# Kernel tuning notes

Hardware: AMD Instinct MI355X
Metric: run time of the kernel (lower is better)

The kernel has to match this reference:

```python
"""Hybrid autoregressive decoder trunk (Hymba-style parallel head groups).

Each of DEPTH layers:
  h = RMSNorm(x)
  one combined input projection h @ w_in, columns partitioned among three head groups:
    A) Mamba-2 SSD (grouped B/C, causal depthwise conv on x/B/C, chunked scan, SiLU gate + gated RMSNorm)
    B) sliding-window (128) grouped-query softmax attention with learned per-head sinks and a
       T5 relative-position bias table shared by all layers, computed in banded 128-query blocks
    C) GLA linear attention with low-rank data-dependent forget gate (chunked), per-head RMSNorm + swish gate
  x = x + concat(A, B, C) @ w_out
  h = RMSNorm(x); x = x + (silu(causal_dwconv3(h @ w_gate)) * (h @ w_up)) @ w_down
Final RMSNorm.
Input x: (BATCH, SEQ, D_MODEL) float32. Output: (BATCH, SEQ, D_MODEL).
"""
import math
import jax
import jax.numpy as jnp
from jax import lax
import numpy as np

D_MODEL = 4096
BATCH = 2
SEQ = 8192
DEPTH = 2

EPS = 1e-6
SSD_W = 2048
SSD_HEAD_DIM = 64
SSD_HEADS = SSD_W // SSD_HEAD_DIM
SSD_GROUPS = 8
SSD_STATE = 128
SSD_CONV = 4
SSD_CHUNK = 128
SSD_CONV_DIM = SSD_W + 2 * SSD_GROUPS * SSD_STATE
SWA_W = 1024
SWA_HEAD_DIM = 64
SWA_HEADS = SWA_W // SWA_HEAD_DIM
SWA_KV_HEADS = 4
WINDOW = 128
REL_BUCKETS = 32
REL_MAX_DIST = 128
GLA_W = 1024
GLA_HEADS = 4
GLA_DV = GLA_W // GLA_HEADS
GLA_DK = GLA_DV // 2
GLA_K_TOT = GLA_HEADS * GLA_DK
GLA_RANK = 16
GLA_TAU = 16.0
GLA_CHUNK = 64
D_MIX = SSD_W + SWA_W + GLA_W
D_FF = 11008
FFN_CONV = 3
SPLIT_SIZES = (SSD_W, SSD_CONV_DIM, SSD_HEADS,
               SWA_W, SWA_KV_HEADS * SWA_HEAD_DIM, SWA_KV_HEADS * SWA_HEAD_DIM,
               GLA_K_TOT, GLA_K_TOT, GLA_W, GLA_W, GLA_RANK)
D_IN = sum(SPLIT_SIZES)


def rmsnorm(x, w):
    xf = x.astype(jnp.float32)
    y = xf * lax.rsqrt(jnp.mean(xf * xf, axis=-1, keepdims=True) + EPS)
    return (y * w.astype(jnp.float32)).astype(x.dtype)


def causal_dwconv(x, w, b):
    K = w.shape[0]
    S = x.shape[1]
    xp = jnp.pad(x, ((0, 0), (K - 1, 0), (0, 0)))
    y = b
    for i in range(K):
        y = y + xp[:, i:i + S] * w[i]
    return y


def t5_bucket(dist):
    max_exact = REL_BUCKETS // 2
    d = jnp.maximum(dist.astype(jnp.float32), 1.0)
    large = max_exact + (jnp.log(d / max_exact) / math.log(REL_MAX_DIST / max_exact)
                         * (REL_BUCKETS - max_exact)).astype(jnp.int32)
    large = jnp.minimum(large, REL_BUCKETS - 1)
    return jnp.where(dist < max_exact, dist, large)


def t5_window_bias(rel_bias):
    qi = jnp.arange(WINDOW)[:, None]
    kj = jnp.arange(2 * WINDOW)[None, :]
    dist = jnp.clip(qi + WINDOW - kj, 0, WINDOW - 1)
    b = rel_bias[t5_bucket(dist)]
    b = jnp.transpose(b, (2, 0, 1))
    return b.reshape(SWA_KV_HEADS, SWA_HEADS // SWA_KV_HEADS, WINDOW, 2 * WINDOW).astype(jnp.float32)


def ssd_chunked(x, dt, A, Bm, Cm):
    b, s, h, p = x.shape
    g, n = Bm.shape[2], Bm.shape[3]
    r = h // g
    L = SSD_CHUNK
    c = s // L
    xd = (x * dt[..., None]).reshape(b, c, L, g, r, p)
    a_cs = jnp.cumsum((dt * A).reshape(b, c, L, g, r), axis=2)
    Bc = Bm.reshape(b, c, L, g, n)
    Cc = Cm.reshape(b, c, L, g, n)
    tril = jnp.tril(jnp.ones((L, L), bool))
    seg = a_cs[:, :, :, None] - a_cs[:, :, None, :]
    decay = jnp.exp(jnp.where(tril[:, :, None, None], seg, -jnp.inf))
    cb = jnp.einsum('bclgn,bcsgn->bclsg', Cc, Bc)
    y_diag = jnp.einsum('bclsgr,bcsgrp->bclgrp', cb[..., None] * decay, xd)
    decay_to_end = jnp.exp(a_cs[:, :, -1:] - a_cs)
    states = jnp.einsum('bcsgn,bcsgrp->bcgrpn', Bc, xd * decay_to_end[..., None])
    chunk_decay = jnp.exp(a_cs[:, :, -1])

    def step(hs, inp):
        st, dec = inp
        return hs * dec[..., None, None] + st, hs

    h0 = jnp.zeros((b, g, r, p, n), jnp.float32)
    _, prev = lax.scan(step, h0, (jnp.moveaxis(states, 1, 0), jnp.moveaxis(chunk_decay, 1, 0)))
    prev = jnp.moveaxis(prev, 0, 1)
    y_off = jnp.einsum('bclgn,bcgrpn->bclgrp', Cc, prev) * jnp.exp(a_cs)[..., None]
    return (y_diag + y_off).reshape(b, s, h, p)


def ssd_mixer(z, xbc, dt_raw, conv_w, conv_b, dt_bias, a_log, d_skip, norm_w):
    Bsz, S, _ = z.shape
    f32 = jnp.float32
    xbc = jax.nn.silu(causal_dwconv(xbc, conv_w, conv_b))
    xs, Bm, Cm = jnp.split(xbc, [SSD_W, SSD_W + SSD_GROUPS * SSD_STATE], axis=-1)
    xs = xs.astype(f32).reshape(Bsz, S, SSD_HEADS, SSD_HEAD_DIM)
    Bm = Bm.astype(f32).reshape(Bsz, S, SSD_GROUPS, SSD_STATE)
    Cm = Cm.astype(f32).reshape(Bsz, S, SSD_GROUPS, SSD_STATE)
    dt = jax.nn.softplus(dt_raw.astype(f32) + dt_bias.astype(f32))
    A = -jnp.exp(a_log.astype(f32))
    y = ssd_chunked(xs, dt, A, Bm, Cm) + xs * d_skip.astype(f32)[:, None]
    y = y.reshape(Bsz, S, SSD_W) * jax.nn.silu(z.astype(f32))
    yg = y.reshape(Bsz, S, SSD_GROUPS, SSD_W // SSD_GROUPS)
    yg = yg * lax.rsqrt(jnp.mean(yg * yg, axis=-1, keepdims=True) + EPS)
    return (yg.reshape(Bsz, S, SSD_W) * norm_w.astype(f32)).astype(z.dtype)


def swa_mixer(q, k, v, sinks, bias, norm_w):
    Bsz, S, _ = q.shape
    W = WINDOW
    nb = S // W
    G = SWA_HEADS // SWA_KV_HEADS
    f32 = jnp.float32
    qb = q.reshape(Bsz, nb, W, SWA_KV_HEADS, G, SWA_HEAD_DIM)
    k = k.reshape(Bsz, S, SWA_KV_HEADS, SWA_HEAD_DIM)
    v = v.reshape(Bsz, S, SWA_KV_HEADS, SWA_HEAD_DIM)

    def band(t):
        prev = jnp.pad(t, ((0, 0), (W, 0), (0, 0), (0, 0)))[:, :S]
        shp = (Bsz, nb, W, SWA_KV_HEADS, SWA_HEAD_DIM)
        return jnp.concatenate([prev.reshape(shp), t.reshape(shp)], axis=2)

    kb, vb = band(k), band(v)
    s = jnp.einsum('bnqhgd,bnkhd->bnhgqk', qb, kb).astype(f32) * (SWA_HEAD_DIM ** -0.5) + bias
    qi = jnp.arange(W)[:, None]
    kj = jnp.arange(2 * W)[None, :]
    dist = qi + W - kj
    valid = (dist >= 0) & (dist < W)
    valid_blk = jnp.where((jnp.arange(nb) == 0)[:, None, None], valid & (kj >= W), valid)
    s = jnp.where(valid_blk[None, :, None, None], s, -jnp.inf)
    sk = sinks.astype(f32).reshape(SWA_KV_HEADS, G)[None, None, :, :, None, None]
    m = jnp.maximum(jnp.max(s, axis=-1, keepdims=True), sk)
    p = jnp.exp(s - m)
    p = p / (jnp.sum(p, axis=-1, keepdims=True) + jnp.exp(sk - m))
    o = jnp.einsum('bnhgqk,bnkhd->bnqhgd', p.astype(v.dtype), vb).reshape(Bsz, S, SWA_W)
    return rmsnorm(o, norm_w)


def gla_mixer(q, k, v, g_out, g_lr, w_gate, b_gate, norm_w):
    Bsz, S, _ = q.shape
    L = GLA_CHUNK
    c = S // L
    f32 = jnp.float32
    log_a = jax.nn.log_sigmoid(g_lr.astype(f32) @ w_gate.astype(f32) + b_gate.astype(f32)) / GLA_TAU
    shp_k = (Bsz, c, L, GLA_HEADS, GLA_DK)
    q = q.astype(f32).reshape(shp_k) * (GLA_DK ** -0.5)
    k = k.astype(f32).reshape(shp_k)
    v = v.astype(f32).reshape(Bsz, c, L, GLA_HEADS, GLA_DV)
    b_cum = jnp.cumsum(log_a.reshape(shp_k), axis=2)
    q_dec = q * jnp.exp(b_cum)
    k_inv = k * jnp.exp(-b_cum)
    causal = jnp.tril(jnp.ones((L, L), bool))
    att = jnp.where(causal, jnp.einsum('bclhk,bcshk->bchls', q_dec, k_inv), 0.0)
    o = jnp.einsum('bchls,bcshv->bclhv', att, v)
    k_end = k * jnp.exp(b_cum[:, :, -1:] - b_cum)
    states = jnp.einsum('bcshk,bcshv->bchkv', k_end, v)
    decay = jnp.exp(b_cum[:, :, -1])

    def step(st_c, inp):
        st, dec = inp
        return st_c * dec[..., None] + st, st_c

    s0 = jnp.zeros((Bsz, GLA_HEADS, GLA_DK, GLA_DV), f32)
    _, prev = lax.scan(step, s0, (jnp.moveaxis(states, 1, 0), jnp.moveaxis(decay, 1, 0)))
    prev = jnp.moveaxis(prev, 0, 1)
    o = o + jnp.einsum('bclhk,bchkv->bclhv', q_dec, prev)
    o = o.reshape(Bsz, S, GLA_HEADS, GLA_DV)
    o = o * lax.rsqrt(jnp.mean(o * o, axis=-1, keepdims=True) + EPS) * norm_w.astype(f32)
    o = o.reshape(Bsz, S, GLA_W) * jax.nn.silu(g_out.astype(f32))
    return o.astype(g_out.dtype)


def setup_inputs(seed: int = 0) -> dict:
    key = jax.random.key(seed)
    ks = jax.random.split(key, 24)
    f32 = jnp.float32
    Ld = DEPTH

    def nrm(k, shape, scale):
        return jax.random.normal(k, shape, f32) * scale

    def gain(k, shape):
        return 1.0 + 0.02 * jax.random.normal(k, shape, f32)

    dt0 = jnp.exp(jax.random.uniform(ks[5], (Ld, SSD_HEADS), f32, math.log(1e-3), math.log(1e-1)))
    dt_bias = dt0 + jnp.log(-jnp.expm1(-dt0))
    a_log = jnp.log(jax.random.uniform(ks[6], (Ld, SSD_HEADS), f32, 1.0, 16.0))
    return {
        "x": nrm(ks[0], (BATCH, SEQ, D_MODEL), 1.0),
        "attn_norm": gain(ks[1], (Ld, D_MODEL)),
        "w_in": nrm(ks[2], (Ld, D_MODEL, D_IN), D_MODEL ** -0.5),
        "ssd_conv_w": nrm(ks[3], (Ld, SSD_CONV, SSD_CONV_DIM), SSD_CONV ** -0.5),
        "ssd_conv_b": nrm(ks[4], (Ld, SSD_CONV_DIM), 0.02),
        "ssd_dt_bias": dt_bias,
        "ssd_a_log": a_log,
        "ssd_d": 1.0 + 0.1 * jax.random.normal(ks[7], (Ld, SSD_HEADS), f32),
        "ssd_norm": gain(ks[8], (Ld, SSD_W)),
        "swa_sinks": nrm(ks[9], (Ld, SWA_HEADS), 1.0),
        "swa_norm": gain(ks[10], (Ld, SWA_W)),
        "gla_w_gate": nrm(ks[11], (Ld, GLA_RANK, GLA_K_TOT), GLA_RANK ** -0.5),
        "gla_b_gate": nrm(ks[12], (Ld, GLA_K_TOT), 0.5),
        "gla_norm": gain(ks[13], (Ld, GLA_DV)),
        "w_out": nrm(ks[14], (Ld, D_MIX, D_MODEL), D_MIX ** -0.5),
        "ffn_norm": gain(ks[15], (Ld, D_MODEL)),
        "w_gate": nrm(ks[16], (Ld, D_MODEL, D_FF), D_MODEL ** -0.5),
        "w_up": nrm(ks[17], (Ld, D_MODEL, D_FF), D_MODEL ** -0.5),
        "ffn_conv_w": nrm(ks[18], (Ld, FFN_CONV, D_FF), FFN_CONV ** -0.5),
        "ffn_conv_b": nrm(ks[19], (Ld, D_FF), 0.02),
        "w_down": nrm(ks[20], (Ld, D_FF, D_MODEL), D_FF ** -0.5),
        "rel_bias": nrm(ks[21], (REL_BUCKETS, SWA_HEADS), 0.5),
        "final_norm": gain(ks[22], (D_MODEL,)),
    }


def reference(x, attn_norm, w_in, ssd_conv_w, ssd_conv_b, ssd_dt_bias, ssd_a_log, ssd_d, ssd_norm,
              swa_sinks, swa_norm, gla_w_gate, gla_b_gate, gla_norm, w_out, ffn_norm, w_gate, w_up,
              ffn_conv_w, ffn_conv_b, w_down, rel_bias, final_norm):
    bias = t5_window_bias(rel_bias)
    split_at = [int(i) for i in np.cumsum(SPLIT_SIZES)[:-1]]
    for l in range(DEPTH):
        h = rmsnorm(x, attn_norm[l])
        proj = h @ w_in[l]
        (z, xbc, dt_raw, sq, sk, sv, gq, gk, gv, gg, glr) = jnp.split(proj, split_at, axis=-1)
        y_a = ssd_mixer(z, xbc, dt_raw, ssd_conv_w[l], ssd_conv_b[l], ssd_dt_bias[l],
                        ssd_a_log[l], ssd_d[l], ssd_norm[l])
        y_b = swa_mixer(sq, sk, sv, swa_sinks[l], bias, swa_norm[l])
        y_c = gla_mixer(gq, gk, gv, gg, glr, gla_w_gate[l], gla_b_gate[l], gla_norm[l])
        x = x + jnp.concatenate([y_a, y_b, y_c], axis=-1) @ w_out[l]
        h = rmsnorm(x, ffn_norm[l])
        gate = causal_dwconv(h @ w_gate[l], ffn_conv_w[l], ffn_conv_b[l])
        x = x + (jax.nn.silu(gate) * (h @ w_up[l])) @ w_down[l]
    return rmsnorm(x, final_norm)
```

## Files before the change

kernel.hip:

```cpp
#include <hip/hip_runtime.h>
#include <cstdio>
#include <cstdint>
namespace pg8 {
#define PG8_LAS __attribute__((address_space(3)))
typedef unsigned short bf16_t;
typedef short bf16x8 __attribute__((ext_vector_type(8)));
typedef float f32x4 __attribute__((ext_vector_type(4)));
typedef unsigned u32x4 __attribute__((ext_vector_type(4)));
constexpr int BM = 256, BK = 64, HALF = 128, HTB = HALF * BK * 2  , STAGE_BYTES = 8 * HTB, NXCD = 8, WGM = 8;

__host__ __device__ __forceinline__ int lds_byte(int r, int c) { const int st = (r >> 4) * 2 + (c >> 5), rr = r & 15, cc = c & 31, ob = rr * 64 + cc * 2; return st * 1024 + (ob ^ (((ob >> 9) & 1) << 5)); }
__host__ __device__ __forceinline__ void stage_rc(int b, int& R, int& C) { const int st = b / 1024, sb = b % 1024, swz = sb ^ (((sb >> 9) & 1) << 5); R = (st >> 1) * 16 + swz / 64; C = (st & 1) * 32 + (swz % 64) / 2; }
__host__ __device__ __forceinline__ int perm32(int rho) { const int n = rho >> 4, i = rho & 15; return 8 * (i >> 2) + 4 * n + (i & 3); }

struct Unit { int pm, pn; };
struct Gemm { const bf16_t* A; const bf16_t* Bt; int M, N, K; };

struct StaticOrder {
    int nM, nN, nwg, G, c, wgm;
    __host__ __device__ void init(int M, int N, int G_, int c_, int wgm_ = WGM) { nM = M / BM; nN = N / BM; nwg = nM * nN; G = G_; c = c_; wgm = wgm_; }
    __host__ __device__ bool next(int i, Unit& u) const {
        const long L = (long)i * G + c; if (L >= nwg) return false;
        int wgid = (int)L; { const int q = nwg / NXCD, r = nwg % NXCD, xcd = wgid % NXCD, off = wgid / NXCD; wgid = (xcd < r ? xcd * (q + 1) : r * (q + 1) + (xcd - r) * q) + off; }
        const int nig = wgm * nN, gid = wgid / nig, fm = gid * wgm, gsz = (nM - fm) < wgm ? (nM - fm) : wgm;
        u.pm = fm + ((wgid % nig) % gsz); u.pn = (wgid % nig) / gsz; return true;
    }
    __device__ __forceinline__ void a_ready(const Unit&) const {}
    __device__ __forceinline__ void done(const Unit&) const {}
};

typedef float f32x2c __attribute__((ext_vector_type(2)));
typedef __bf16 bf16x2c __attribute__((ext_vector_type(2)));
__device__ __forceinline__ unsigned cvt_pk_bf16(float lo, float hi) { const f32x2c v = {lo, hi}; return __builtin_bit_cast(unsigned, __builtin_convertvector(v, bf16x2c)); }

struct EpiBf16 {
    static constexpr bool PERM = true, AFTER_DRAIN = false;
    bf16_t* O; int ldc;
    __device__ __forceinline__ void operator()(const f32x4 (&acc)[2][2][4][2], const Unit& u, int wr, int wc, int fr, int fq) const {
        const int row0 = u.pm * BM + wr * 64 + fr; const int col0 = u.pn * BM + wc * 32 + 8 * fq;
#pragma unroll
        for (int ai = 0; ai < 2; ++ai)
#pragma unroll
            for (int m = 0; m < 4; ++m) { bf16_t* rowp = O + (size_t)(row0 + ai * HALF + m * 16) * ldc + col0;
#pragma unroll
                for (int bj = 0; bj < 2; ++bj) { const f32x4 v0 = acc[ai][bj][m][0], v1 = acc[ai][bj][m][1];
                    u32x4 w; w.x = cvt_pk_bf16(v0[0], v0[1]); w.y = cvt_pk_bf16(v0[2], v0[3]); w.z = cvt_pk_bf16(v1[0], v1[1]); w.w = cvt_pk_bf16(v1[2], v1[3]);
                    *(u32x4*)(rowp + bj * HALF) = w; } }
    }
};
template <int CTRL> __device__ __forceinline__ float dpp_old(float old, float v) { return __int_as_float(__builtin_amdgcn_update_dpp(__float_as_int(old), __float_as_int(v), CTRL, 0xf, 0xf, false)); }
struct EpiGateUp {
    static constexpr bool PERM = true, AFTER_DRAIN = false;
    bf16_t* ACT; const float* cw; const float* cb; float* HTG; float* HTU; float* HBG; int dff;
    __device__ __forceinline__ void operator()(const f32x4 (&acc)[2][2][4][2], const Unit& u, int wr, int wc, int fr, int fq) const {
        const int j0 = u.pn * 128 + wc * 32 + 8 * fq;
        float w0[8], w1[8], w2[8], bb[8];
#pragma unroll
        for (int h = 0; h < 2; ++h) { const f32x4 a = *(const f32x4*)(cw + j0 + 4 * h), b = *(const f32x4*)(cw + dff + j0 + 4 * h), c = *(const f32x4*)(cw + 2 * dff + j0 + 4 * h), d = *(const f32x4*)(cb + j0 + 4 * h);
#pragma unroll
            for (int e = 0; e < 4; ++e) { w0[4 * h + e] = a[e]; w1[4 * h + e] = b[e]; w2[4 * h + e] = c[e]; bb[4 * h + e] = d[e]; } }
#pragma unroll
        for (int ai = 0; ai < 2; ++ai) {
            const int rowb = u.pm * BM + ai * HALF + wr * 64; const size_t blk = (size_t)(rowb >> 6);
#pragma unroll
            for (int m = 0; m < 4; ++m) {
                const int row = rowb + 16 * m + fr; float o[8];
#pragma unroll
                for (int n = 0; n < 2; ++n)
#pragma unroll
                    for (int e = 0; e < 4; ++e) { const int k = 4 * n + e; const float g0 = acc[ai][0][m][n][e], up = acc[ai][1][m][n][e]; const float gp = m > 0 ? acc[ai][0][m > 0 ? m - 1 : 0][n][e] : 0.f;
                        const float g1 = dpp_old<0x111>(dpp_old<0x121>(0.f, gp), g0), g2 = dpp_old<0x112>(dpp_old<0x122>(0.f, gp), g0);
                        const float gc = bb[k] + w0[k] * g2 + w1[k] * g1 + w2[k] * g0; o[k] = gc * __builtin_amdgcn_rcpf(1.f + __expf(-gc)) * up; }
                u32x4 w; w.x = cvt_pk_bf16(o[0], o[1]); w.y = cvt_pk_bf16(o[2], o[3]); w.z = cvt_pk_bf16(o[4], o[5]); w.w = cvt_pk_bf16(o[6], o[7]);
                if (!(m == 0 && fr < 2)) __builtin_nontemporal_store(w, (u32x4*)(ACT + (size_t)row * dff + j0));
                if (m == 0 && fr < 2) { float* pg = HTG + (blk * 2 + fr) * dff + j0; float* pu = HTU + (blk * 2 + fr) * dff + j0;
                    *(f32x4*)pg = acc[ai][0][0][0]; *(f32x4*)(pg + 4) = acc[ai][0][0][1]; *(f32x4*)pu = acc[ai][1][0][0]; *(f32x4*)(pu + 4) = acc[ai][1][0][1]; }
                if (m == 3 && fr >= 14) { float* pg = HBG + (blk * 2 + (fr - 14)) * dff + j0; *(f32x4*)pg = acc[ai][0][3][0]; *(f32x4*)(pg + 4) = acc[ai][0][3][1]; }
            }
        }
    }
};
struct EpiProjConv {
    static constexpr bool PERM = true, AFTER_DRAIN = false;
    bf16_t* O; int ldc; bf16_t* XBC; const float* cw; const float* cb; float* HT; float* HB;
    __device__ __forceinline__ void operator()(const f32x4 (&acc)[2][2][4][2], const Unit& u, int wr, int wc, int fr, int fq) const {
        if (u.pn < 8 || u.pn >= 24) {
            const int row0 = u.pm * BM + wr * 64 + fr; const int col0 = u.pn * BM + wc * 32 + 8 * fq;
#pragma unroll
            for (int ai = 0; ai < 2; ++ai)
#pragma unroll
                for (int m = 0; m < 4; ++m) { bf16_t* rowp = O + (size_t)(row0 + ai * HALF + m * 16) * ldc + col0;
#pragma unroll
                    for (int bj = 0; bj < 2; ++bj) { const f32x4 v0 = acc[ai][bj][m][0], v1 = acc[ai][bj][m][1];
                        u32x4 w; w.x = cvt_pk_bf16(v0[0], v0[1]); w.y = cvt_pk_bf16(v0[2], v0[3]); w.z = cvt_pk_bf16(v1[0], v1[1]); w.w = cvt_pk_bf16(v1[2], v1[3]);
                        __builtin_nontemporal_store(w, (u32x4*)(rowp + bj * HALF)); } }
            return;
        }
#pragma unroll
        for (int bj = 0; bj < 2; ++bj) {
            const int c0 = (u.pn - 8) * BM + bj * HALF + wc * 32 + 8 * fq;
            float wv[4][8], bb[8];
#pragma unroll
            for (int h = 0; h < 2; ++h) { const f32x4 d = *(const f32x4*)(cb + c0 + 4 * h);
#pragma unroll
                for (int e = 0; e < 4; ++e) bb[4 * h + e] = d[e];
#pragma unroll
                for (int i = 0; i < 4; ++i) { const f32x4 a = *(const f32x4*)(cw + i * 4096 + c0 + 4 * h);
#pragma unroll
                    for (int e = 0; e < 4; ++e) wv[i][4 * h + e] = a[e]; } }
#pragma unroll
            for (int ai = 0; ai < 2; ++ai) {
                const int rowb = u.pm * BM + ai * HALF + wr * 64; const size_t blk = (size_t)(rowb >> 6);
#pragma unroll
                for (int m = 0; m < 4; ++m) {
                    const int row = rowb + 16 * m + fr; float o[8];
#pragma unroll
                    for (int n = 0; n < 2; ++n)
#pragma unroll
                        for (int e = 0; e < 4; ++e) { const int k = 4 * n + e; const float x0 = acc[ai][bj][m][n][e]; const float xp = m > 0 ? acc[ai][bj][m > 0 ? m - 1 : 0][n][e] : 0.f;
                            const float x1 = dpp_old<0x111>(dpp_old<0x121>(0.f, xp), x0), x2 = dpp_old<0x112>(dpp_old<0x122>(0.f, xp), x0), x3 = dpp_old<0x113>(dpp_old<0x123>(0.f, xp), x0);
                            const float a = bb[k] + wv[0][k] * x3 + wv[1][k] * x2 + wv[2][k] * x1 + wv[3][k] * x0; o[k] = a * __builtin_amdgcn_rcpf(1.f + __expf(-a)); }
                    u32x4 w; w.x = cvt_pk_bf16(o[0], o[1]); w.y = cvt_pk_bf16(o[2], o[3]); w.z = cvt_pk_bf16(o[4], o[5]); w.w = cvt_pk_bf16(o[6], o[7]);
                    if (!(m == 0 && fr < 3)) __builtin_nontemporal_store(w, (u32x4*)(XBC + (size_t)row * 4096 + c0));
                    if (m == 0 && fr < 3) { float* p = HT + (blk * 3 + fr) * 4096 + c0; *(f32x4*)p = acc[ai][bj][0][0]; *(f32x4*)(p + 4) = acc[ai][bj][0][1]; }
                    if (m == 3 && fr >= 13) { float* p = HB + (blk * 3 + (fr - 13)) * 4096 + c0; *(f32x4*)p = acc[ai][bj][3][0]; *(f32x4*)(p + 4) = acc[ai][bj][3][1]; }
                }
            }
        }
    }
};
struct EpiRes {
    static constexpr bool PERM = false, AFTER_DRAIN = false;
    const float* base; float* out; int ldc;
    __device__ __forceinline__ void operator()(const f32x4 (&acc)[2][2][4][2], const Unit& u, int wr, int wc, int fr, int fq) const {
        const int row0 = u.pm * BM + wr * 64 + fr, col0 = u.pn * BM + wc * 32 + 4 * fq;
#pragma unroll
        for (int ai = 0; ai < 2; ++ai)
#pragma unroll
            for (int m = 0; m < 4; ++m) { const size_t off = (size_t)(row0 + ai * HALF + m * 16) * ldc + col0;
#pragma unroll
                for (int bj = 0; bj < 2; ++bj)
#pragma unroll
                    for (int n = 0; n < 2; ++n) { const f32x4 bs = *(const f32x4*)(base + off + bj * HALF + n * 16); *(f32x4*)(out + off + bj * HALF + n * 16) = bs + acc[ai][bj][m][n]; } }
    }
};
template <class Epi, class Sched, bool ALIGN_EPI = false, bool SP2 = false>
__device__ __forceinline__ void gemm_phase(PG8_LAS unsigned char* lds, const Gemm g, const Sched& S, const Epi& E) {
    const int tid = threadIdx.x, wid = __builtin_amdgcn_readfirstlane(tid >> 6), lane = tid & 63, wr = wid >> 2, wc = wid & 3, fr = lane & 15, fq = lane >> 4;
    const int K = g.K, nt = K / BK;
    unsigned voffA[2], voffB[2];
#pragma unroll
    for (int i = 0; i < 2; ++i) { int R, C; stage_rc(tid * 16 + i * 8192, R, C); const int Rb = Epi::PERM ? ((R & ~31) + perm32(R & 31)) : R;
        voffA[i] = (unsigned)(R * K + C) * 2u; voffB[i] = (unsigned)(Rb * K + C) * 2u; }
    const size_t kstep = (size_t)(BK * 2);
    const size_t hstep = (size_t)HALF * K * 2;
    const size_t tstep = 2 * hstep;
    const unsigned ldsw = (unsigned)wid * 1024u;
    const int aoff = lds_byte(wr * 64 + fr, fq * 8), boff = lds_byte(wc * 32 + fr, fq * 8);
#define PG8_SA(b, h) (((b) * 2 + (h)) * HTB)
#define PG8_SB(b, h) ((4 + (b) * 2 + (h)) * HTB)
#define PG8_STAGE(bufoff, gbase, voff) do { _Pragma("unroll") for (int _i = 0; _i < 2; ++_i) \
        __builtin_amdgcn_global_load_lds((const unsigned*)((const char*)(gbase) + (voff)[_i]), (PG8_LAS unsigned*)(lds + (bufoff) + ldsw + _i * 8192), 16, 0, 0); } while (0)
#define PG8_LDA(dst, b, h) do { _Pragma("unroll") for (int m = 0; m < 4; ++m) _Pragma("unroll") for (int k = 0; k < 2; ++k) dst[m][k] = *(const PG8_LAS bf16x8*)(lds + PG8_SA(b, h) + aoff + m * 2048 + k * 1024); } while (0)
#define PG8_LDB(dst, b, h) do { _Pragma("unroll") for (int n = 0; n < 2; ++n) _Pragma("unroll") for (int k = 0; k < 2; ++k) dst[n][k] = *(const PG8_LAS bf16x8*)(lds + PG8_SB(b, h) + boff + n * 2048 + k * 1024); } while (0)
#define PG8_MMA(ai, bj, At, Bt) do { __builtin_amdgcn_s_setprio(1); _Pragma("unroll") for (int m = 0; m < 4; ++m) _Pragma("unroll") for (int n = 0; n < 2; ++n) _Pragma("unroll") for (int k = 0; k < 2; ++k) \
        acc[ai][bj][m][n] = __builtin_amdgcn_mfma_f32_16x16x32_bf16(Bt[n][k], At[m][k], acc[ai][bj][m][n], 0, 0, 0); __builtin_amdgcn_s_setprio(0); } while (0)
#define PG8_WAIT_V(n) asm volatile("s_waitcnt vmcnt(" #n ")" ::: "memory")
#define PG8_WAIT_L(n) asm volatile("s_waitcnt lgkmcnt(" #n ")" ::: "memory")
#define PG8_BAR __builtin_amdgcn_s_barrier()
#define PG8_SCHED __builtin_amdgcn_sched_barrier(0)
    Unit cur, nxt; int ui = 0;
    if (!S.next(0, cur)) return;
    f32x4 acc[2][2][4][2];
#pragma unroll
    for (int a = 0; a < 2; ++a)
#pragma unroll
        for (int b = 0; b < 2; ++b)
#pragma unroll
            for (int m = 0; m < 4; ++m)
#pragma unroll
                for (int n = 0; n < 2; ++n) acc[a][b][m][n] = (f32x4){0.f, 0.f, 0.f, 0.f};
    bf16x8 At[4][2], B0[2][2], B1[2][2];
    const char* cA = (const char*)g.A + (size_t)cur.pm * tstep; const char* cB = (const char*)g.Bt + (size_t)cur.pn * tstep;
    S.a_ready(cur);
    if constexpr (SP2) {
        PG8_STAGE(PG8_SB(0, 0), cB, voffB); PG8_STAGE(PG8_SB(0, 1), cB + hstep, voffB); PG8_STAGE(PG8_SA(0, 0), cA, voffA); PG8_STAGE(PG8_SA(0, 1), cA + hstep, voffA);
        if (wr == 1) PG8_BAR;
        PG8_WAIT_V(2); PG8_BAR;
        PG8_STAGE(PG8_SB(1, 0), cB + kstep, voffB); PG8_STAGE(PG8_SA(1, 0), cA + kstep, voffA); PG8_STAGE(PG8_SB(1, 1), cB + hstep + kstep, voffB);
        PG8_WAIT_V(6); PG8_BAR;
    } else {
        PG8_STAGE(PG8_SB(0, 0), cB, voffB); PG8_STAGE(PG8_SA(0, 0), cA, voffA); PG8_STAGE(PG8_SB(0, 1), cB + hstep, voffB); PG8_STAGE(PG8_SA(0, 1), cA + hstep, voffA);
        if (wr == 1) PG8_BAR;
        PG8_WAIT_V(4); PG8_BAR;
        PG8_STAGE(PG8_SB(1, 0), cB + kstep, voffB); PG8_STAGE(PG8_SA(1, 0), cA + kstep, voffA); PG8_STAGE(PG8_SB(1, 1), cB + hstep + kstep, voffB);
        PG8_WAIT_V(6); PG8_BAR;
    }
    for (;;) {
        const bool has_next = S.next(ui + 1, nxt);
        const char* nA = has_next ? (const char*)g.A + (size_t)nxt.pm * tstep : cA; const char* nB = has_next ? (const char*)g.Bt + (size_t)nxt.pn * tstep : cB;
        for (int t = 0; t < nt; t += 2) {
            const bool last = (t == nt - 2);
            const char* a1 = cA + (size_t)(t + 1) * kstep;
            const char* a2 = last ? nA : cA + (size_t)(t + 2) * kstep; const char* b2 = last ? nB : cB + (size_t)(t + 2) * kstep;
            const char* a3 = a2 + kstep; const char* b3 = b2 + kstep;
            if (last && has_next) S.a_ready(nxt);
            if constexpr (SP2) {
            PG8_LDB(B0, 0, 0); PG8_LDB(B1, 0, 1); PG8_SCHED; PG8_LDA(At, 0, 0); PG8_STAGE(PG8_SA(1, 1), a1 + hstep, voffA);
            PG8_WAIT_V(8); PG8_WAIT_L(0); PG8_BAR; PG8_MMA(0, 0, At, B0); PG8_MMA(0, 1, At, B1); PG8_BAR; PG8_SCHED;
            PG8_LDA(At, 0, 1); PG8_STAGE(PG8_SB(0, 0), b2, voffB); PG8_STAGE(PG8_SB(0, 1), b2 + hstep, voffB); PG8_STAGE(PG8_SA(0, 0), a2, voffA);
            PG8_WAIT_V(8); PG8_WAIT_L(0); PG8_BAR; PG8_MMA(1, 0, At, B0); PG8_MMA(1, 1, At, B1); PG8_BAR; PG8_SCHED;
            PG8_LDB(B0, 1, 0); PG8_LDB(B1, 1, 1); PG8_SCHED; PG8_LDA(At, 1, 0); PG8_STAGE(PG8_SA(0, 1), a2 + hstep, voffA);
            PG8_WAIT_V(8); PG8_WAIT_L(0); PG8_BAR; PG8_MMA(0, 0, At, B0); PG8_MMA(0, 1, At, B1); PG8_BAR; PG8_SCHED;
            PG8_LDA(At, 1, 1); PG8_STAGE(PG8_SB(1, 0), b3, voffB); PG8_STAGE(PG8_SB(1, 1), b3 + hstep, voffB); PG8_STAGE(PG8_SA(1, 0), a3, voffA);
            PG8_WAIT_V(8); PG8_WAIT_L(0); PG8_BAR; PG8_MMA(1, 0, At, B0); PG8_MMA(1, 1, At, B1); PG8_BAR; PG8_SCHED;
            } else {
            PG8_LDB(B0, 0, 0); PG8_SCHED; PG8_LDA(At, 0, 0); PG8_STAGE(PG8_SA(1, 1), a1 + hstep, voffA);
            PG8_WAIT_L(8); PG8_BAR; PG8_WAIT_L(0); PG8_MMA(0, 0, At, B0); PG8_BAR; PG8_SCHED;
            PG8_LDB(B1, 0, 1); PG8_STAGE(PG8_SB(0, 0), b2, voffB);
            PG8_BAR; PG8_WAIT_L(0); PG8_MMA(0, 1, At, B1); PG8_BAR;
            PG8_LDA(At, 0, 1); PG8_STAGE(PG8_SA(0, 0), a2, voffA);
            PG8_BAR; PG8_WAIT_L(0); PG8_MMA(1, 0, At, B0); PG8_BAR; PG8_SCHED;
            PG8_STAGE(PG8_SB(0, 1), b2 + hstep, voffB);
            PG8_WAIT_V(6); PG8_BAR; PG8_MMA(1, 1, At, B1); PG8_BAR;
            PG8_LDB(B0, 1, 0); PG8_SCHED; PG8_LDA(At, 1, 0); PG8_STAGE(PG8_SA(0, 1), a2 + hstep, voffA);
            PG8_WAIT_L(8); PG8_BAR; PG8_WAIT_L(0); PG8_MMA(0, 0, At, B0); PG8_BAR; PG8_SCHED;
            PG8_LDB(B1, 1, 1); PG8_STAGE(PG8_SB(1, 0), b3, voffB);
            PG8_BAR; PG8_WAIT_L(0); PG8_MMA(0, 1, At, B1); PG8_BAR;
            PG8_LDA(At, 1, 1); PG8_STAGE(PG8_SA(1, 0), a3, voffA);
            PG8_BAR; PG8_WAIT_L(0); PG8_MMA(1, 0, At, B0); PG8_BAR; PG8_SCHED;
            PG8_STAGE(PG8_SB(1, 1), b3 + hstep, voffB);
            PG8_WAIT_V(6); PG8_BAR; PG8_MMA(1, 1, At, B1); PG8_BAR;
            }
        }
        if constexpr (ALIGN_EPI) { if (wr == 0) PG8_BAR; }
        if constexpr (!Epi::AFTER_DRAIN) { E(acc, cur, wr, wc, fr, fq); S.done(cur); }
        if (!has_next) break;
#pragma unroll
        for (int a = 0; a < 2; ++a)
#pragma unroll
            for (int b = 0; b < 2; ++b)
#pragma unroll
                for (int m = 0; m < 4; ++m)
#pragma unroll
                    for (int n = 0; n < 2; ++n) acc[a][b][m][n] = (f32x4){0.f, 0.f, 0.f, 0.f};
        cur = nxt; cA = nA; cB = nB; ++ui;
        if constexpr (ALIGN_EPI) { if (wr == 1) PG8_BAR; }
    }
    PG8_WAIT_V(0);
    if constexpr (!ALIGN_EPI) { if (wr == 0) PG8_BAR; }
    PG8_BAR;
    if constexpr (Epi::AFTER_DRAIN) { E.fused(acc, cur, wr, wc, fr, fq, lds, wid, lane); S.done(cur); }
#undef PG8_SA
#undef PG8_SB
#undef PG8_STAGE
#undef PG8_LDA
#undef PG8_LDB
#undef PG8_MMA
#undef PG8_WAIT_V
#undef PG8_WAIT_L
#undef PG8_BAR
#undef PG8_SCHED
}
}

constexpr int NWAVES = 8, NTHR = NWAVES * 64;
constexpr int BATCH = 2, SEQ = 8192, M = BATCH * SEQ, DM = 4096, DEPTH = 2;
constexpr int SSD_W = 2048, SSD_H = 32, SSD_CD = 4096;
constexpr int SWA_W = 1024, SWA_H = 16;
constexpr int GLA_W = 1024, GLA_KT = 512;
constexpr int DFF = 11008, DIN = 10800, DINP = 11008, DGU = 2 * DFF;
constexpr float EPS = 1e-6f;
constexpr int C_Z = 0, C_XBC = 2048, C_DT = 6144, C_SQ = 6176, C_SK = 7200, C_SV = 7456, C_GQ = 7712, C_GK = 8224, C_GV = 8736, C_GG = 9760, C_GLR = 10784;
enum { I_X = 0, I_ATTN_NORM, I_W_IN, I_SSD_CONV_W, I_SSD_CONV_B, I_SSD_DT_BIAS, I_SSD_A_LOG, I_SSD_D, I_SSD_NORM, I_SWA_SINKS, I_SWA_NORM, I_GLA_W_GATE, I_GLA_B_GATE, I_GLA_NORM,
       I_W_OUT, I_FFN_NORM, I_W_GATE, I_W_UP, I_FFN_CONV_W, I_FFN_CONV_B, I_W_DOWN, I_REL_BIAS, I_FINAL_NORM, N_IN };

constexpr size_t MiB = 1u << 20;
constexpr size_t WS_CTL = 0, CTL_BYTES = 1 * MiB;
constexpr size_t WS_WIN = 1 * MiB;
constexpr size_t WS_WOUT = 87 * MiB;
constexpr size_t WS_WGU = 119 * MiB;
constexpr size_t WS_WDN = 291 * MiB;
constexpr size_t WS_H = 377 * MiB;
constexpr size_t WS_R = 505 * MiB;
constexpr size_t WS_PROJ = WS_R;
constexpr size_t WS_XBC = WS_R + 344 * MiB;
constexpr size_t WS_QD = WS_R + 472 * MiB;
constexpr size_t WS_KI = WS_R + 488 * MiB;
constexpr size_t WS_DT = WS_R + 520 * MiB;
constexpr size_t WS_ACS = WS_R + 522 * MiB;
constexpr size_t WS_DEC = WS_R + 524 * MiB;
constexpr size_t WS_GDEC = WS_R + 525 * MiB;
constexpr size_t WS_ST = WS_R + 528 * MiB;
constexpr size_t WS_PV = WS_R + 656 * MiB;
constexpr size_t WS_GST = WS_R + 720 * MiB;
constexpr size_t WS_GPV = WS_R + 848 * MiB;
constexpr size_t WS_OSWA = WS_R + 912 * MiB;
constexpr size_t WS_Y = WS_R + 976 * MiB;
constexpr size_t WS_ACT = WS_R + 688 * MiB;
constexpr size_t WS_HTG = WS_R + 1032 * MiB, WS_HTU = WS_R + 1054 * MiB, WS_HBG = WS_R + 1076 * MiB;
constexpr size_t WS_XHT = WS_R + 504 * MiB, WS_XHB = WS_R + 1104 * MiB;
constexpr size_t WS_END = WS_R + 1120 * MiB;
static_assert(DEPTH == 2 && (size_t)DINP * DM * 2 == 86 * MiB && (size_t)DGU * DM * 2 == 172 * MiB && (size_t)M * DINP * 2 == 344 * MiB , "ws map");
constexpr int CW_BAR = 4096;

constexpr int RING_BYTES = 131072;
constexpr int MISC_OFF = 147456 - 256;
constexpr int LDS_BYTES = 147456;

#define GAS __attribute__((address_space(1)))
#define LAS __attribute__((address_space(3)))
typedef unsigned short bf16;
typedef unsigned v4u __attribute__((ext_vector_type(4)));
typedef unsigned v2u __attribute__((ext_vector_type(2)));
typedef float f32x4 __attribute__((ext_vector_type(4)));
typedef GAS unsigned gu32;
typedef float f32x2c __attribute__((ext_vector_type(2)));
#define RLX_AGENT __ATOMIC_RELAXED, __HIP_MEMORY_SCOPE_AGENT
#define LDS_WAIT() asm volatile("s_waitcnt lgkmcnt(0)" ::: "memory")
__device__ __forceinline__ unsigned f2bf(float f) { unsigned u = __builtin_bit_cast(unsigned, f); return (u + 0x7fffu + ((u >> 16) & 1u)) >> 16; }
__device__ __forceinline__ unsigned pk2(float lo, float hi) { return pg8::cvt_pk_bf16(lo, hi); }
__device__ __forceinline__ float bflo(unsigned w) { return __uint_as_float(w << 16); }
__device__ __forceinline__ float bfhi(unsigned w) { return __uint_as_float(w & 0xffff0000u); }
__device__ __forceinline__ float bf1(bf16 h) { return __uint_as_float((unsigned)h << 16); }
__device__ __forceinline__ float silu_f(float x) { return x * __builtin_amdgcn_rcpf(1.f + __expf(-x)); }
__device__ __forceinline__ float wave_sum(float v) {
#pragma unroll
    for (int o = 1; o < 64; o <<= 1) v += __shfl_xor(v, o);
    return v;
}
template <int CTRL> __device__ __forceinline__ float dpp_f(float v) { return __int_as_float(__builtin_amdgcn_update_dpp(0, __float_as_int(v), CTRL, 0xf, 0xf, false)); }
__device__ __forceinline__ float row16_sum(float v) { v += dpp_f<0xB1>(v); v += dpp_f<0x4E>(v); v += dpp_f<0x124>(v); v += dpp_f<0x128>(v); return v; }
__device__ __forceinline__ float pair_sum(float v) { return v + dpp_f<0xB1>(v); }
#define XB_TMO      128
#define XB_XCNT(j)  (256  + 64 * (j))
#define XB_XSUB(j)  (1280 + 64 * (j))
#define XB_XGEN(j)  (2304 + 64 * (j))
#define XB_TOP      3328
#define XB_TOPGEN   3392
#define XCD_BAR_WORDS 3456
#define XB_SPIN_CAP (1u << 18)

__device__ __forceinline__ unsigned xb_ld(unsigned* p)              { return __hip_atomic_load(p, __ATOMIC_RELAXED, __HIP_MEMORY_SCOPE_AGENT); }
__device__ __forceinline__ unsigned xb_add(unsigned* p, unsigned v) { return __hip_atomic_fetch_add(p, v, __ATOMIC_RELAXED, __HIP_MEMORY_SCOPE_AGENT); }
__device__ __forceinline__ unsigned xb_xcc_id() { return (unsigned)__builtin_amdgcn_s_getreg((3 << 11) | 20) & 0xFu; }
#define XB_SPIN(cond, bar) do { unsigned _sp = 0; while (cond) { __builtin_amdgcn_s_sleep(1); \
    if ((++_sp & 255u) == 0u) { if (xb_ld(&(bar)[XB_TMO])) break; if (_sp > XB_SPIN_CAP) { atomicAdd(&(bar)[XB_TMO], 1u); break; } } } } while (0)

struct XcdBarrier {
    unsigned* bar; unsigned x;
    volatile LAS unsigned* st;
};

__device__ __forceinline__ XcdBarrier xcd_barrier_post(unsigned* bar, volatile LAS unsigned* st) {
    XcdBarrier b; b.bar = bar; b.x = xb_xcc_id(); b.st = st;
    if (threadIdx.x == 0) (void)xb_add(&bar[XB_XCNT(b.x)], 1u);
    return b;
}
__device__ __forceinline__ void xcd_barrier_complete(unsigned* bar, unsigned x, unsigned& nloc, unsigned& nx) {
    const unsigned G = gridDim.x * gridDim.y * gridDim.z;
    unsigned sum, cnt, mine, sp = 0u;
    for (;;) {
        sum = 0u; cnt = 0u; mine = 0u;
#pragma unroll
        for (unsigned j = 0; j < 16; ++j) { const unsigned c = xb_ld(&bar[XB_XCNT(j)]); sum += c; cnt += (c > 0u) ? 1u : 0u; mine = (j == x) ? c : mine; }
        if (sum == G) break;
        __builtin_amdgcn_s_sleep(1);
        if ((++sp & 255u) == 0u) { if (xb_ld(&bar[XB_TMO])) break; if (sp > XB_SPIN_CAP) { atomicAdd(&bar[XB_TMO], 1u); break; } }
    }
    nloc = mine > 0u ? mine : 1u; nx = cnt > 0u ? cnt : 1u;
}

__device__ __forceinline__ void xcd_barrier(const XcdBarrier& b) {
    asm volatile("s_waitcnt vmcnt(0)" ::: "memory");
    __syncthreads();
    if (threadIdx.x == 0) {
        unsigned* bar = b.bar;
        __builtin_amdgcn_s_waitcnt(0);
        unsigned nloc = b.st[0], nx = b.st[1];
        if (nloc == 0u) { xcd_barrier_complete(bar, b.x, nloc, nx); b.st[0] = nloc; b.st[1] = nx; }
        const unsigned old = xb_add(&bar[XB_XSUB(b.x)], 1u);
        const unsigned gen = old / nloc;
        if (old + 1u == (gen + 1u) * nloc) {
            __builtin_amdgcn_fence(__ATOMIC_RELEASE, "agent");
            asm volatile("s_waitcnt vmcnt(0)" ::: "memory");
            const unsigned og = xb_add(&bar[XB_TOP], 1u);
            const unsigned tg = og / nx;
            if (og + 1u == (tg + 1u) * nx) xb_add(&bar[XB_TOPGEN], 1u);
            else XB_SPIN(xb_ld(&bar[XB_TOPGEN]) == tg, bar);
            __builtin_amdgcn_fence(__ATOMIC_ACQUIRE, "agent");
            xb_add(&bar[XB_XGEN(b.x)], 1u);
            asm volatile("s_waitcnt vmcnt(0)" ::: "memory");
        } else {
            XB_SPIN(xb_ld(&bar[XB_XGEN(b.x)]) == gen, bar);
            __builtin_amdgcn_fence(__ATOMIC_ACQUIRE, "agent");
            asm volatile("s_waitcnt vmcnt(0)" ::: "memory");
        }
    }
    __syncthreads();
}

struct Args { const float* in[N_IN]; float* out; unsigned char* ws; int ph_lo, ph_hi, li, pad; };
struct Ctx {
    LAS unsigned char* lds;
    int tid, lane, wave, G, bid;
    const float* const* in; float* out; unsigned char* ws;
};
__device__ const unsigned char T5_BUCKET[128] = {0, 1, 2, 3, 4, 5, 6, 7, 8, 9, 10, 11, 12, 13, 14, 15, 16, 16, 16, 17, 17, 18, 18, 18, 19, 19, 19, 20, 20, 20, 20, 21, 21, 21, 21, 22, 22, 22, 22, 22, 23, 23, 23, 23, 23, 23, 24, 24, 24, 24, 24, 24, 25, 25, 25, 25, 25, 25, 25, 26, 26, 26, 26, 26, 26, 26, 26, 27, 27, 27, 27, 27, 27, 27, 27, 27, 27, 28, 28, 28, 28, 28, 28, 28, 28, 28, 28, 29, 29, 29, 29, 29, 29, 29, 29, 29, 29, 29, 29, 30, 30, 30, 30, 30, 30, 30, 30, 30, 30, 30, 30, 30, 30, 31, 31, 31, 31, 31, 31, 31, 31, 31, 31, 31, 31, 31, 31, 31};

struct TItem { const float* src; bf16* dst; int N, K, nvalid; };
constexpr int CV_NITEMS = 32 * 86 * 3 + 32 * 32 + 86 * 32;
__device__ __forceinline__ TItem titem_decode(Ctx& C, int l, int it) {
    constexpr int I_IN = 32 * 86, I_OUT = 32 * 32, I_G = 32 * 86;
    TItem t; int r = it, kb, nb;
    if (r < I_IN) { kb = r / 86; nb = r % 86; t.N = DIN; t.K = DM; t.src = C.in[I_W_IN] + (size_t)l * DM * DIN; t.dst = (bf16*)(C.ws + WS_WIN) + (size_t)(128 * nb) * DM; }
    else if ((r -= I_IN) < I_OUT) { kb = r / 32; nb = r % 32; t.N = DM; t.K = DM; t.src = C.in[I_W_OUT] + (size_t)l * DM * DM; t.dst = (bf16*)(C.ws + WS_WOUT) + (size_t)(128 * nb) * DM; }
    else if ((r -= I_OUT) < I_G) { kb = r / 86; nb = r % 86; t.N = DFF; t.K = DM; t.src = C.in[I_W_GATE] + (size_t)l * DM * DFF; t.dst = (bf16*)(C.ws + WS_WGU) + (size_t)(256 * nb) * DM; }
    else if ((r -= I_G) < I_G) { kb = r / 86; nb = r % 86; t.N = DFF; t.K = DM; t.src = C.in[I_W_UP] + (size_t)l * DM * DFF; t.dst = (bf16*)(C.ws + WS_WGU) + (size_t)(256 * nb + 128) * DM; }
    else { r -= I_G; kb = r / 32; nb = r % 32; t.N = DM; t.K = DFF; t.src = C.in[I_W_DOWN] + (size_t)l * DFF * DM; t.dst = (bf16*)(C.ws + WS_WDN) + (size_t)(128 * nb) * DFF; }
    t.src += (size_t)(128 * kb) * t.N + 128 * nb; t.dst += 128 * kb;
    const int rem = t.N - 128 * nb; t.nvalid = rem >= 128 ? 128 : (rem > 0 ? rem : 0);
    return t;
}
__device__ __forceinline__ void titem_load(const TItem& t, f32x4 (&v)[8], int wave, int lane) {
    const bool nv = 4 * (lane & 31) < t.nvalid; const float* p = t.src + (size_t)(16 * wave + 2 * (lane >> 5)) * t.N + 4 * (lane & 31);
#pragma unroll
    for (int i = 0; i < 4; ++i) { v[2 * i] = nv ? *(const GAS f32x4*)(p + (size_t)(4 * i) * t.N) : (f32x4){0.f, 0.f, 0.f, 0.f}; v[2 * i + 1] = nv ? *(const GAS f32x4*)(p + (size_t)(4 * i + 1) * t.N) : (f32x4){0.f, 0.f, 0.f, 0.f}; }
}
__device__ __forceinline__ void titem_store(const TItem& t, const f32x4 (&v)[8], LAS unsigned* T, int tid, int wave, int lane) {
    __syncthreads();
    { const int kd = 8 * wave + (lane >> 5);
#pragma unroll
      for (int i = 0; i < 4; ++i)
#pragma unroll
          for (int e = 0; e < 4; ++e) T[(4 * (lane & 31) + e) * 65 + ((kd + 2 * i) ^ ((lane & 31) >> 3))] = pg8::cvt_pk_bf16(v[2 * i][e], v[2 * i + 1][e]); }
    __syncthreads();
    const int ch = tid & 15;
#pragma unroll
    for (int ps = 0; ps < 4; ++ps) { const int n = 32 * ps + (tid >> 4); const LAS unsigned* s = T + n * 65 + 4 * ch;
        v4u o; o.x = s[0 ^ ps]; o.y = s[1 ^ ps]; o.z = s[2 ^ ps]; o.w = s[3 ^ ps];
        *(GAS v4u*)(t.dst + (size_t)n * t.K + 8 * ch) = o; }
}
__device__ __forceinline__ void convert_weights(Ctx& C, int l) {
    LAS unsigned* T = (LAS unsigned*)C.lds;
    int it = C.bid; if (it >= CV_NITEMS) return;
    TItem cur = titem_decode(C, l, it); f32x4 va[8], vb[8];
    titem_load(cur, va, C.wave, C.lane);
    for (;;) {
        int nx = it + C.G; TItem tn = cur; const bool hn = nx < CV_NITEMS;
        if (hn) { tn = titem_decode(C, l, nx); titem_load(tn, vb, C.wave, C.lane); }
        titem_store(cur, va, T, C.tid, C.wave, C.lane);
        if (!hn) break;
        nx += C.G; const bool hn2 = nx < CV_NITEMS; TItem t2 = tn;
        if (hn2) { t2 = titem_decode(C, l, nx); titem_load(t2, va, C.wave, C.lane); }
        titem_store(tn, vb, T, C.tid, C.wave, C.lane);
        if (!hn2) break;
        cur = t2; it = nx;
    }
    __syncthreads();
}
__device__ __forceinline__ float row_ssq(const f32x4 (&v)[16]) { float ss = 0.f;
#pragma unroll
    for (int j = 0; j < 16; ++j) ss += (v[j].x * v[j].x + v[j].y * v[j].y) + (v[j].z * v[j].z + v[j].w * v[j].w);
    return ss; }
__device__ __forceinline__ void rmsnorm_phase(Ctx& C, const float* X, const float* w, bf16* H) {
    const int gw = C.bid * NWAVES + C.wave, NGW = C.G * NWAVES, lane = C.lane;
    const GAS f32x4* wr = (const GAS f32x4*)w + lane;
    for (int m = gw; m < M; m += 2 * NGW) {
        const int m2 = m + NGW; const bool h2 = m2 < M;
        const GAS f32x4* x0 = (const GAS f32x4*)(X + (size_t)m * DM) + lane; const GAS f32x4* x1 = (const GAS f32x4*)(X + (size_t)(h2 ? m2 : m) * DM) + lane;
        f32x4 v0[16], v1[16];
#pragma unroll
        for (int j = 0; j < 16; ++j) v0[j] = x0[64 * j];
#pragma unroll
        for (int j = 0; j < 16; ++j) v1[j] = x1[64 * j];
        const float r0 = 1.f / sqrtf(wave_sum(row_ssq(v0)) * (1.f / DM) + EPS), r1 = 1.f / sqrtf(wave_sum(row_ssq(v1)) * (1.f / DM) + EPS);
        GAS v2u* o0 = (GAS v2u*)(H + (size_t)m * DM) + lane; GAS v2u* o1 = (GAS v2u*)(H + (size_t)m2 * DM) + lane;
#pragma unroll
        for (int j = 0; j < 16; ++j) { const f32x4 g = wr[64 * j]; v2u o; o.x = pk2(v0[j].x * r0 * g.x, v0[j].y * r0 * g.y); o.y = pk2(v0[j].z * r0 * g.z, v0[j].w * r0 * g.w); o0[64 * j] = o;
            if (h2) { v2u p; p.x = pk2(v1[j].x * r1 * g.x, v1[j].y * r1 * g.y); p.y = pk2(v1[j].z * r1 * g.z, v1[j].w * r1 * g.w); o1[64 * j] = p; } }
    }
}
__device__ __forceinline__ void final_norm_phase(Ctx& C, float* X, const float* w) {
    const int gw = C.bid * NWAVES + C.wave, NGW = C.G * NWAVES, lane = C.lane;
    const GAS f32x4* wr = (const GAS f32x4*)w + lane;
    for (int m = gw; m < M; m += 2 * NGW) {
        const int m2 = m + NGW; const bool h2 = m2 < M;
        GAS f32x4* x0 = (GAS f32x4*)(X + (size_t)m * DM) + lane; GAS f32x4* x1 = (GAS f32x4*)(X + (size_t)(h2 ? m2 : m) * DM) + lane;
        f32x4 v0[16], v1[16];
#pragma unroll
        for (int j = 0; j < 16; ++j) v0[j] = x0[64 * j];
#pragma unroll
        for (int j = 0; j < 16; ++j) v1[j] = x1[64 * j];
        const float r0 = 1.f / sqrtf(wave_sum(row_ssq(v0)) * (1.f / DM) + EPS), r1 = 1.f / sqrtf(wave_sum(row_ssq(v1)) * (1.f / DM) + EPS);
#pragma unroll
        for (int j = 0; j < 16; ++j) { const f32x4 g = wr[64 * j]; x0[64 * j] = v0[j] * r0 * g; if (h2) x1[64 * j] = v1[j] * r1 * g; }
    }
}

typedef short bf16x8 __attribute__((ext_vector_type(8)));
typedef short s16x4 __attribute__((ext_vector_type(4)));
__device__ __forceinline__ f32x4 mfma16(bf16x8 a, bf16x8 b, f32x4 c) { return __builtin_amdgcn_mfma_f32_16x16x32_bf16(a, b, c, 0, 0, 0); }
__device__ __forceinline__ bf16x8 pack8(f32x4 lo, f32x4 hi) { v4u w; w.x = pg8::cvt_pk_bf16(lo.x, lo.y); w.y = pg8::cvt_pk_bf16(lo.z, lo.w); w.z = pg8::cvt_pk_bf16(hi.x, hi.y); w.w = pg8::cvt_pk_bf16(hi.z, hi.w); return __builtin_bit_cast(bf16x8, w); }
__device__ __forceinline__ bf16x8 gfrag(const bf16* Mx, size_t ld, int row0, int k0, int lane) { return *(const GAS bf16x8*)(Mx + (size_t)(row0 + (lane & 15)) * ld + k0 + 8 * (lane >> 4)); }
__device__ __forceinline__ bf16x8 trfrag(const LAS unsigned char* img, int stride, int r0, int r1, int col0, int lane) {
    const int q = (lane & 15) >> 2, p = lane & 3;
    const s16x4 a = __builtin_amdgcn_ds_read_tr16_b64_v4i16((LAS s16x4*)(img + (r0 + q) * stride + (col0 + 4 * p) * 2));
    const s16x4 b = __builtin_amdgcn_ds_read_tr16_b64_v4i16((LAS s16x4*)(img + (r1 + q) * stride + (col0 + 4 * p) * 2));
    return __builtin_shufflevector(a, b, 0, 1, 2, 3, 4, 5, 6, 7);
}
__device__ __forceinline__ float xsum4(float v) { v += __shfl_xor(v, 16); v += __shfl_xor(v, 32); return v; }
__device__ __forceinline__ float xmax4(float v) { v = fmaxf(v, __shfl_xor(v, 16)); v = fmaxf(v, __shfl_xor(v, 32)); return v; }

constexpr int SWA_VSTRIDE = 144;
constexpr int SWA_V_BYTES = 192 * SWA_VSTRIDE;
__device__ __forceinline__ void swa_unit_mfma(Ctx& C, int l, int unit) {
    const int b = unit >> 7, qb = unit & 127, q0 = qb * 64;
    const int tid = C.tid, lane = C.lane, w = C.wave, c = lane & 15, hq = lane >> 4;
    LAS unsigned char* Vimg = C.lds;
    LAS float* tb = (LAS float*)(C.lds + 30720);
    LAS float* ssqx = (LAS float*)(C.lds + 30720 + 12288);
    const bf16* PROJ = (const bf16*)(C.ws + WS_PROJ); float* OSWA = (float*)(C.ws + WS_OSWA); bf16* Y = (bf16*)(C.ws + WS_Y);
    const bf16* Pb = PROJ + (size_t)b * SEQ * DINP;
    __syncthreads();
    for (int i = tid; i < 16 * 192; i += NTHR) { const int hd = i / 192, x = i % 192, dist = x - 32; tb[i] = (dist >= 0 && dist < 128) ? C.in[I_REL_BIAS][T5_BUCKET[dist] * SWA_H + hd] : 0.f; }
    if (tid < 16 * 9) *(LAS v4u*)(Vimg + (192 + tid / 9) * SWA_VSTRIDE + 16 * (tid % 9)) = (v4u){0u, 0u, 0u, 0u};
    const int g = w >> 1, qhalf = w & 1;
    float ssq0 = 0.f, ssq1 = 0.f;
    for (int kvh = 0; kvh < 4; ++kvh) {
        const int head = kvh * 4 + g;
        __syncthreads();
#pragma unroll
        for (int it = 0; it < 3; ++it) { const int idx = tid + NTHR * it, j = idx >> 3, cg = idx & 7; int s = q0 - 128 + j; s = s < 0 ? 0 : s;
            const v4u v = *(const GAS v4u*)(Pb + (size_t)s * DINP + C_SV + kvh * 64 + 8 * cg); *(LAS v4u*)(Vimg + j * SWA_VSTRIDE + 16 * cg) = v; }
        __syncthreads();
        const float sink = C.in[I_SWA_SINKS][l * SWA_H + head];
#pragma nounroll
        for (int qt = 0; qt < 2; ++qt) {
            const int j0 = 32 * qhalf + 16 * qt;
            const bf16x8 qf0 = gfrag(Pb + C_SQ + head * 64, DINP, q0 + j0, 0, lane), qf1 = gfrag(Pb + C_SQ + head * 64, DINP, q0 + j0, 32, lane);
            f32x4 sacc[10];
#pragma unroll
            for (int kt = 0; kt < 10; ++kt) {
                int srow = q0 - 128 + j0 + 16 * kt + c; srow = srow < 0 ? 0 : srow; srow = srow > q0 + 63 ? q0 + 63 : srow;
                const bf16* kp = Pb + (size_t)srow * DINP + C_SK + kvh * 64 + 8 * hq;
                const bf16x8 k0 = *(const GAS bf16x8*)kp, k1 = *(const GAS bf16x8*)(kp + 32);
                f32x4 a = (f32x4){0.f, 0.f, 0.f, 0.f}; a = mfma16(k0, qf0, a); a = mfma16(k1, qf1, a); sacc[kt] = a;
            }
            float mx = sink;
#pragma unroll
            for (int kt = 0; kt < 10; ++kt)
#pragma unroll
                for (int r = 0; r < 4; ++r) { const int dist = c + 128 - 16 * kt - 4 * hq - r; const int s = q0 - 128 + j0 + 16 * kt + 4 * hq + r;
                    const bool valid = (dist >= 0) && (dist < 128) && (s >= 0);
                    const float sc = valid ? sacc[kt][r] * 0.125f + tb[head * 192 + dist + 32] : -1e30f;
                    sacc[kt][r] = sc; mx = fmaxf(mx, sc); }
            mx = xmax4(mx); float sum = 0.f;
#pragma unroll
            for (int kt = 0; kt < 10; ++kt)
#pragma unroll
                for (int r = 0; r < 4; ++r) { const float p = __expf(sacc[kt][r] - mx); sacc[kt][r] = p; sum += p; }
            sum = xsum4(sum); const float inv = 1.f / (sum + __expf(sink - mx));
            f32x4 oacc[4];
#pragma unroll
            for (int dt = 0; dt < 4; ++dt) oacc[dt] = (f32x4){0.f, 0.f, 0.f, 0.f};
#pragma unroll
            for (int ks = 0; ks < 5; ++ks) { const bf16x8 pf = pack8(sacc[2 * ks], sacc[2 * ks + 1]);
#pragma unroll
                for (int dt = 0; dt < 4; ++dt) oacc[dt] = mfma16(trfrag(Vimg, SWA_VSTRIDE, j0 + 32 * ks + 4 * hq, j0 + 32 * ks + 16 + 4 * hq, 16 * dt, lane), pf, oacc[dt]); }
            float sq = 0.f; float* op = OSWA + (size_t)(b * SEQ + q0 + j0 + c) * SWA_W + head * 64 + 4 * hq;
#pragma unroll
            for (int dt = 0; dt < 4; ++dt) { const f32x4 o = oacc[dt] * inv; sq += (o.x * o.x + o.y * o.y) + (o.z * o.z + o.w * o.w); *(GAS f32x4*)(op + 16 * dt) = o; }
            if (qt == 0) ssq0 += sq; else ssq1 += sq;
        }
    }
    ssq0 = xsum4(ssq0); ssq1 = xsum4(ssq1);
    if (hq == 0) { ssqx[w * 32 + c] = ssq0; ssqx[w * 32 + 16 + c] = ssq1; }
    asm volatile("s_waitcnt vmcnt(0)" ::: "memory");
    __syncthreads();
    const float* swa_norm = C.in[I_SWA_NORM] + (size_t)l * SWA_W;
#pragma nounroll
    for (int qt = 0; qt < 2; ++qt) { const int qi = 16 * qt + c;
        const float tot = ssqx[(qhalf + 0) * 32 + qi] + ssqx[(qhalf + 2) * 32 + qi] + ssqx[(qhalf + 4) * 32 + qi] + ssqx[(qhalf + 6) * 32 + qi];
        const float rstd = 1.f / sqrtf(tot * (1.f / 1024.f) + EPS);
        const size_t row = (size_t)(b * SEQ + q0 + 32 * qhalf + qi);
#pragma unroll
        for (int kvh = 0; kvh < 4; ++kvh)
#pragma unroll
            for (int dt = 0; dt < 4; ++dt) { const int col = (kvh * 4 + g) * 64 + 16 * dt + 4 * hq; const f32x4 o = *(const GAS f32x4*)(OSWA + row * SWA_W + col); const f32x4 gn = *(const GAS f32x4*)(swa_norm + col);
                v2u ow; ow.x = pk2(o.x * rstd * gn.x, o.y * rstd * gn.y); ow.y = pk2(o.z * rstd * gn.z, o.w * rstd * gn.w); *(GAS v2u*)(Y + row * DM + 2048 + col) = ow; } }
}

constexpr int N_SWA_UNITS = BATCH * (SEQ / 64);

constexpr int SSD_L = 128, SSD_NC = SEQ / SSD_L, GLA_L = 64, GLA_NC = SEQ / GLA_L;
constexpr int N_SSD_CU = BATCH * SSD_NC * 8, N_GLA_CU = BATCH * GLA_NC * 4;
constexpr int XI_STRIDE = 528, BI_STRIDE = 272;

__device__ __forceinline__ void prep_phase(Ctx& C, int l) {
    const bf16* PROJ = (const bf16*)(C.ws + WS_PROJ); bf16* XBC = (bf16*)(C.ws + WS_XBC);
    const int tid = C.tid, lane = C.lane;
    { const int gw0 = C.bid * NWAVES + C.wave;
      float* DT = (float*)(C.ws + WS_DT); float* ACS = (float*)(C.ws + WS_ACS); float* DEC = (float*)(C.ws + WS_DEC);
      for (int item = gw0; item < BATCH * SSD_NC * SSD_H; item += C.G * NWAVES) {
          const int h = item & 31, bc = item >> 5; const size_t r0 = (size_t)bc * SSD_L + 2 * lane;
          const float dtb = C.in[I_SSD_DT_BIAS][l * SSD_H + h], Ah = -expf(C.in[I_SSD_A_LOG][l * SSD_H + h]);
          const float x0 = bf1(PROJ[r0 * DINP + C_DT + h]) + dtb, x1 = bf1(PROJ[(r0 + 1) * DINP + C_DT + h]) + dtb;
          const float d0 = x0 > 20.f ? x0 : log1pf(expf(x0)), d1 = x1 > 20.f ? x1 : log1pf(expf(x1));
          const float a0 = d0 * Ah, a1 = d1 * Ah;
          float incl = a0 + a1;
#pragma unroll
          for (int o = 1; o < 64; o <<= 1) { const float t = __shfl_up(incl, o); if (lane >= o) incl += t; }
          const float c1 = incl, c0 = incl - a1;
          DT[r0 * SSD_H + h] = d0; DT[(r0 + 1) * SSD_H + h] = d1; ACS[r0 * SSD_H + h] = c0; ACS[(r0 + 1) * SSD_H + h] = c1;
          if (lane == 63) DEC[bc * SSD_H + h] = expf(c1);
      } }
    { const float* conv_w = C.in[I_SSD_CONV_W] + (size_t)l * 4 * SSD_CD; const float* conv_b = C.in[I_SSD_CONV_B] + (size_t)l * SSD_CD;
      const float* HT = (const float*)(C.ws + WS_XHT); const float* HB = (const float*)(C.ws + WS_XHB);
      constexpr int NIT = (M / 64) * 3 * 1024;
      for (int it = C.bid * NTHR + tid; it < NIT; it += C.G * NTHR) {
          const int c4 = it & 1023, ri = it >> 10, i = ri % 3, blk = ri / 3, c0 = 4 * c4; const bool first = (blk % (SEQ / 64)) == 0;
          f32x4 sq[6]; const f32x4 z4 = (f32x4){0.f, 0.f, 0.f, 0.f};
#pragma unroll
          for (int j = 0; j < 3; ++j) { sq[j] = first ? z4 : *(const GAS f32x4*)(HB + ((size_t)(blk - 1) * 3 + j) * 4096 + c0); sq[3 + j] = *(const GAS f32x4*)(HT + ((size_t)blk * 3 + j) * 4096 + c0); }
          const f32x4 x3 = i == 0 ? sq[0] : (i == 1 ? sq[1] : sq[2]), x2 = i == 0 ? sq[1] : (i == 1 ? sq[2] : sq[3]), x1 = i == 0 ? sq[2] : (i == 1 ? sq[3] : sq[4]), x0 = i == 0 ? sq[3] : (i == 1 ? sq[4] : sq[5]);
          const f32x4 w0 = *(const GAS f32x4*)(conv_w + c0), w1 = *(const GAS f32x4*)(conv_w + 4096 + c0), w2 = *(const GAS f32x4*)(conv_w + 2 * 4096 + c0), w3 = *(const GAS f32x4*)(conv_w + 3 * 4096 + c0), bb = *(const GAS f32x4*)(conv_b + c0);
          f32x4 o;
#pragma unroll
          for (int e = 0; e < 4; ++e) o[e] = silu_f(bb[e] + w0[e] * x3[e] + w1[e] * x2[e] + w2[e] * x1[e] + w3[e] * x0[e]);
          v2u ow; ow.x = pk2(o.x, o.y); ow.y = pk2(o.z, o.w); *(GAS v2u*)(XBC + (size_t)(64 * blk + i) * SSD_CD + c0) = ow;
      } }
    { LAS float* glr = (LAS float*)C.lds;
      bf16* QD = (bf16*)(C.ws + WS_QD); bf16* KI = (bf16*)(C.ws + WS_KI); float* GDEC = (float*)(C.ws + WS_GDEC);
      const float* w_gate = C.in[I_GLA_W_GATE] + (size_t)l * 16 * GLA_KT; const float bgv = C.in[I_GLA_B_GATE][l * GLA_KT + tid];
      float wg[16];
#pragma unroll
      for (int r = 0; r < 16; ++r) wg[r] = w_gate[r * GLA_KT + tid];
      for (int ck = C.bid; ck < BATCH * GLA_NC; ck += C.G) {
          const size_t row0 = (size_t)ck * GLA_L;
          __syncthreads();
          if (tid < 128) { const int t = tid >> 1, hf = tid & 1; const v4u r = *(const GAS v4u*)(PROJ + (row0 + t) * DINP + C_GLR + 8 * hf);
              *(LAS f32x4*)(glr + t * 16 + 8 * hf) = (f32x4){bflo(r.x), bfhi(r.x), bflo(r.y), bfhi(r.y)}; *(LAS f32x4*)(glr + t * 16 + 8 * hf + 4) = (f32x4){bflo(r.z), bfhi(r.z), bflo(r.w), bfhi(r.w)}; }
          __syncthreads();
          float cum = 0.f;
#pragma unroll 8
          for (int t = 0; t < GLA_L; ++t) {
              const float qv = bf1(PROJ[(row0 + t) * DINP + C_GQ + tid]), kv = bf1(PROJ[(row0 + t) * DINP + C_GK + tid]);
              float z = bgv;
#pragma unroll
              for (int r4 = 0; r4 < 4; ++r4) { const f32x4 gv = *(const LAS f32x4*)(glr + t * 16 + 4 * r4); z += gv.x * wg[4 * r4] + gv.y * wg[4 * r4 + 1] + gv.z * wg[4 * r4 + 2] + gv.w * wg[4 * r4 + 3]; }
              const float ls = fminf(z, 0.f) - __logf(1.f + __expf(-fabsf(z))); cum += ls * 0.0625f;
              QD[(row0 + t) * GLA_KT + tid] = (bf16)f2bf(qv * 0.08838834764831845f * __expf(cum)); KI[(row0 + t) * GLA_KT + tid] = (bf16)f2bf(kv * __expf(-cum));
          }
          GDEC[(size_t)ck * GLA_KT + tid] = __expf(cum);
      } }
}

__device__ __forceinline__ void gla_c1_unit(Ctx& C, int unit) {
    const int h = unit & 3, ck = unit >> 2; const size_t row0 = (size_t)ck * GLA_L;
    const int tid = C.tid, lane = C.lane, w = C.wave, c = lane & 15, hq = lane >> 4;
    LAS unsigned char* KEimg = C.lds; LAS unsigned char* Vimg = C.lds + 64 * BI_STRIDE;
    const bf16* PROJ = (const bf16*)(C.ws + WS_PROJ); const bf16* KI = (const bf16*)(C.ws + WS_KI); const float* GDEC = (const float*)(C.ws + WS_GDEC); bf16* GST = (bf16*)(C.ws + WS_GST);
    __syncthreads();
    { const int cg = tid & 15; const f32x4 d0 = *(const GAS f32x4*)(GDEC + (size_t)ck * GLA_KT + h * 128 + 8 * cg), d1 = *(const GAS f32x4*)(GDEC + (size_t)ck * GLA_KT + h * 128 + 8 * cg + 4);
#pragma unroll
      for (int it = 0; it < 2; ++it) { const int t = (tid + NTHR * it) >> 4; const v4u r = *(const GAS v4u*)(KI + (row0 + t) * GLA_KT + h * 128 + 8 * cg);
          v4u o; o.x = pk2(bflo(r.x) * d0.x, bfhi(r.x) * d0.y); o.y = pk2(bflo(r.y) * d0.z, bfhi(r.y) * d0.w); o.z = pk2(bflo(r.z) * d1.x, bfhi(r.z) * d1.y); o.w = pk2(bflo(r.w) * d1.z, bfhi(r.w) * d1.w);
          *(LAS v4u*)(KEimg + t * BI_STRIDE + 16 * cg) = o; } }
#pragma unroll
    for (int it = 0; it < 4; ++it) { const int idx = tid + NTHR * it, t = idx >> 5, cg = idx & 31; *(LAS v4u*)(Vimg + t * XI_STRIDE + 16 * cg) = *(const GAS v4u*)(PROJ + (row0 + t) * DINP + C_GV + h * 256 + 8 * cg); }
    __syncthreads();
    f32x4 acc[16];
#pragma unroll
    for (int nt = 0; nt < 16; ++nt) acc[nt] = (f32x4){0.f, 0.f, 0.f, 0.f};
#pragma unroll
    for (int ks = 0; ks < 2; ++ks) { const bf16x8 af = trfrag(KEimg, BI_STRIDE, 32 * ks + 8 * hq, 32 * ks + 8 * hq + 4, 16 * w, lane);
#pragma unroll
        for (int nt = 0; nt < 16; ++nt) acc[nt] = mfma16(af, trfrag(Vimg, XI_STRIDE, 32 * ks + 8 * hq, 32 * ks + 8 * hq + 4, 16 * nt, lane), acc[nt]); }
    bf16* gp = GST + (size_t)unit * 32768 + 16 * w + 4 * hq;
#pragma unroll
    for (int nt = 0; nt < 16; ++nt) { v2u o; o.x = pk2(acc[nt].x, acc[nt].y); o.y = pk2(acc[nt].z, acc[nt].w); *(GAS v2u*)(gp + (size_t)(16 * nt + c) * 128) = o; }
}

__device__ __forceinline__ void scan_phase(Ctx& C) {
    const bf16* GST = (const bf16*)(C.ws + WS_GST); bf16* GPV = (bf16*)(C.ws + WS_GPV); const float* GDEC = (const float*)(C.ws + WS_GDEC);
    const bf16* ST = (const bf16*)(C.ws + WS_ST); bf16* PV = (bf16*)(C.ws + WS_PV); const float* DEC = (const float*)(C.ws + WS_DEC);
    constexpr int N_G = BATCH * 4 * 256 * 64, N_S = BATCH * SSD_H * 64 * 32;
    for (int it = C.bid * NTHR + C.tid; it < N_S; it += C.G * NTHR) {
        const int n4 = it & 31, p = (it >> 5) & 63, h = (it >> 11) & 31, b = it >> 16;
        f32x4 run = (f32x4){0.f, 0.f, 0.f, 0.f};
#pragma unroll 8
        for (int c = 0; c < SSD_NC; ++c) { const size_t u = (size_t)(b * SSD_NC + c) * SSD_H + h; const size_t off = u * 8192 + p * 128 + 4 * n4;
            const v2u xr = *(const GAS v2u*)(ST + off); const f32x4 x = (f32x4){bflo(xr.x), bfhi(xr.x), bflo(xr.y), bfhi(xr.y)}; const float d = DEC[u];
            v2u o; o.x = pk2(run.x, run.y); o.y = pk2(run.z, run.w); *(GAS v2u*)(PV + off) = o;
            run = run * d + x; }
    }
    for (int it = C.bid * NTHR + C.tid; it < N_G; it += C.G * NTHR) {
        const int k2 = it & 63, v = (it >> 6) & 255, h = (it >> 14) & 3, b = it >> 16;
        float r0 = 0.f, r1 = 0.f;
#pragma unroll 8
        for (int c = 0; c < GLA_NC; ++c) { const size_t ck = (size_t)(b * GLA_NC + c); const size_t off = (ck * 4 + h) * 32768 + v * 128 + 2 * k2;
            const unsigned xr = *(const GAS unsigned*)(GST + off); const f32x2c d = *(const GAS f32x2c*)(GDEC + ck * GLA_KT + h * 128 + 2 * k2);
            *(GAS unsigned*)(GPV + off) = pk2(r0, r1);
            r0 = r0 * d.x + bflo(xr); r1 = r1 * d.y + bfhi(xr); }
    }
}

constexpr int GC3_GP_OFF = 64 * XI_STRIDE, GC3_XCH_OFF = GC3_GP_OFF + 256 * BI_STRIDE;
__device__ __forceinline__ void gla_c3_unit(Ctx& C, int l, int unit) {
    const int h = unit & 3, ck = unit >> 2; const size_t row0 = (size_t)ck * GLA_L;
    const int tid = C.tid, lane = C.lane, w = C.wave, c = lane & 15, hq = lane >> 4;
    LAS unsigned char* Vimg = C.lds; LAS unsigned char* GPimg = C.lds + GC3_GP_OFF; LAS float* xch = (LAS float*)(C.lds + GC3_XCH_OFF);
    const bf16* PROJ = (const bf16*)(C.ws + WS_PROJ); const bf16* QD = (const bf16*)(C.ws + WS_QD); const bf16* KI = (const bf16*)(C.ws + WS_KI); const bf16* GPV = (const bf16*)(C.ws + WS_GPV); bf16* Y = (bf16*)(C.ws + WS_Y);
    const int lt = w >> 1, vh = w & 1; const size_t row = row0 + 16 * lt + c;
    __syncthreads();
    { const bf16* gpv = GPV + (size_t)unit * 32768;
      v4u tv[4], tg[8];
#pragma unroll
      for (int it = 0; it < 4; ++it) { const int idx = tid + NTHR * it, t = idx >> 5, cg = idx & 31; tv[it] = *(const GAS v4u*)(PROJ + (row0 + t) * DINP + C_GV + h * 256 + 8 * cg); }
#pragma unroll
      for (int it = 0; it < 8; ++it) { const int idx = tid + NTHR * it; tg[it] = *(const GAS v4u*)(gpv + (size_t)idx * 8); }
#pragma unroll
      for (int it = 0; it < 4; ++it) { const int idx = tid + NTHR * it, t = idx >> 5, cg = idx & 31; *(LAS v4u*)(Vimg + t * XI_STRIDE + 16 * cg) = tv[it]; }
#pragma unroll
      for (int it = 0; it < 8; ++it) { const int idx = tid + NTHR * it, v = idx >> 4, cg = idx & 15; *(LAS v4u*)(GPimg + v * BI_STRIDE + 16 * cg) = tg[it]; } }
    bf16x8 qf[4];
#pragma unroll
    for (int ks = 0; ks < 4; ++ks) qf[ks] = gfrag(QD + row0 * GLA_KT + h * 128, GLA_KT, 16 * lt, 32 * ks, lane);
    v2u ggv[8];
#pragma unroll
    for (int vt = 0; vt < 8; ++vt) ggv[vt] = *(const GAS v2u*)(PROJ + row * DINP + C_GG + h * 256 + 16 * (8 * vh + vt) + 4 * hq);
    f32x4 att[4];
#pragma unroll
    for (int st = 0; st < 4; ++st) { f32x4 a = (f32x4){0.f, 0.f, 0.f, 0.f};
        if (st <= lt) {
#pragma unroll
            for (int ks = 0; ks < 4; ++ks) a = mfma16(gfrag(KI + row0 * GLA_KT + h * 128, GLA_KT, 16 * st, 32 * ks, lane), qf[ks], a);
#pragma unroll
            for (int r = 0; r < 4; ++r) if (16 * st + 4 * hq + r > 16 * lt + c) a[r] = 0.f;
        }
        att[st] = a; }
    __syncthreads();
    f32x4 oacc[8];
#pragma unroll
    for (int vt = 0; vt < 8; ++vt) oacc[vt] = (f32x4){0.f, 0.f, 0.f, 0.f};
#pragma unroll
    for (int ks = 0; ks < 4; ++ks)
#pragma unroll
        for (int vt = 0; vt < 8; ++vt) oacc[vt] = mfma16(*(const LAS bf16x8*)(GPimg + (16 * (8 * vh + vt) + c) * BI_STRIDE + (32 * ks + 8 * hq) * 2), qf[ks], oacc[vt]);
#pragma unroll
    for (int ks2 = 0; ks2 < 2; ++ks2) { const bf16x8 pf = pack8(att[2 * ks2], att[2 * ks2 + 1]);
#pragma unroll
        for (int vt = 0; vt < 8; ++vt) oacc[vt] = mfma16(trfrag(Vimg, XI_STRIDE, 32 * ks2 + 4 * hq, 32 * ks2 + 16 + 4 * hq, 16 * (8 * vh + vt), lane), pf, oacc[vt]); }
    float ssq = 0.f;
#pragma unroll
    for (int vt = 0; vt < 8; ++vt) ssq += (oacc[vt].x * oacc[vt].x + oacc[vt].y * oacc[vt].y) + (oacc[vt].z * oacc[vt].z + oacc[vt].w * oacc[vt].w);
    ssq = xsum4(ssq);
    if (hq == 0) xch[w * 16 + c] = ssq;
    __syncthreads();
    const float rstd = 1.f / sqrtf((xch[w * 16 + c] + xch[(w ^ 1) * 16 + c]) * (1.f / 256.f) + EPS);
    const float* gla_norm = C.in[I_GLA_NORM] + (size_t)l * 256;
#pragma unroll
    for (int vt = 0; vt < 8; ++vt) { const int v0 = 16 * (8 * vh + vt) + 4 * hq; const f32x4 gn = *(const GAS f32x4*)(gla_norm + v0); const v2u gg = ggv[vt];
        const f32x4 o = oacc[vt]; v2u ow; ow.x = pk2(o.x * rstd * gn.x * silu_f(bflo(gg.x)), o.y * rstd * gn.y * silu_f(bfhi(gg.x))); ow.y = pk2(o.z * rstd * gn.z * silu_f(bflo(gg.y)), o.w * rstd * gn.w * silu_f(bfhi(gg.y)));
        *(GAS v2u*)(Y + row * DM + 3072 + h * 256 + v0) = ow; }
}

__device__ __forceinline__ void ssd_c1_unit(Ctx& C, int unit) {
    const int g = unit & 7, bc = unit >> 3; const size_t row0 = (size_t)bc * SSD_L;
    const int tid = C.tid, lane = C.lane, w = C.wave, c = lane & 15, hq = lane >> 4;
    LAS float* acs = (LAS float*)C.lds; LAS float* dts = acs + 512;
    LAS unsigned char* XWimg = C.lds + 4096; LAS unsigned char* Bimg = C.lds + 4096 + 128 * XI_STRIDE;
    const bf16* XBC = (const bf16*)(C.ws + WS_XBC); const float* DT = (const float*)(C.ws + WS_DT); const float* ACS = (const float*)(C.ws + WS_ACS); bf16* ST = (bf16*)(C.ws + WS_ST);
    __syncthreads();
    { const int t = tid >> 2, hh = tid & 3; acs[hh * 128 + t] = ACS[(row0 + t) * SSD_H + 4 * g + hh]; dts[hh * 128 + t] = DT[(row0 + t) * SSD_H + 4 * g + hh]; }
    __syncthreads();
#pragma unroll
    for (int it = 0; it < 8; ++it) { const int idx = tid + NTHR * it, t = idx >> 5, cg = idx & 31, hh = cg >> 3; const float wgt = __expf(acs[hh * 128 + 127] - acs[hh * 128 + t]) * dts[hh * 128 + t];
        const v4u r = *(const GAS v4u*)(XBC + (row0 + t) * SSD_CD + g * 256 + 8 * cg);
        v4u o; o.x = pk2(bflo(r.x) * wgt, bfhi(r.x) * wgt); o.y = pk2(bflo(r.y) * wgt, bfhi(r.y) * wgt); o.z = pk2(bflo(r.z) * wgt, bfhi(r.z) * wgt); o.w = pk2(bflo(r.w) * wgt, bfhi(r.w) * wgt);
        *(LAS v4u*)(XWimg + t * XI_STRIDE + 16 * cg) = o; }
#pragma unroll
    for (int it = 0; it < 4; ++it) { const int idx = tid + NTHR * it, t = idx >> 4, cg = idx & 15; *(LAS v4u*)(Bimg + t * BI_STRIDE + 16 * cg) = *(const GAS v4u*)(XBC + (row0 + t) * SSD_CD + 2048 + g * 128 + 8 * cg); }
    __syncthreads();
    const int hh = w >> 1, ph = w & 1;
    f32x4 acc[8][2];
#pragma unroll
    for (int mt = 0; mt < 8; ++mt) { acc[mt][0] = (f32x4){0.f, 0.f, 0.f, 0.f}; acc[mt][1] = (f32x4){0.f, 0.f, 0.f, 0.f}; }
#pragma unroll
    for (int ks = 0; ks < 4; ++ks) { const int r0 = 32 * ks + 8 * hq;
        const bf16x8 x0 = trfrag(XWimg, XI_STRIDE, r0, r0 + 4, hh * 64 + 32 * ph, lane), x1 = trfrag(XWimg, XI_STRIDE, r0, r0 + 4, hh * 64 + 32 * ph + 16, lane);
#pragma unroll
        for (int mt = 0; mt < 8; ++mt) { const bf16x8 bf = trfrag(Bimg, BI_STRIDE, r0, r0 + 4, 16 * mt, lane); acc[mt][0] = mfma16(bf, x0, acc[mt][0]); acc[mt][1] = mfma16(bf, x1, acc[mt][1]); } }
    bf16* sp = ST + ((size_t)bc * SSD_H + 4 * g + hh) * 8192 + 4 * hq;
#pragma unroll
    for (int mt = 0; mt < 8; ++mt)
#pragma unroll
        for (int pt = 0; pt < 2; ++pt) { v2u o; o.x = pk2(acc[mt][pt].x, acc[mt][pt].y); o.y = pk2(acc[mt][pt].z, acc[mt][pt].w); *(GAS v2u*)(sp + (size_t)(32 * ph + 16 * pt + c) * 128 + 16 * mt) = o; }
}

constexpr int SC3_X_OFF = 4096, SC3_PV_OFF = SC3_X_OFF + 128 * XI_STRIDE, SC3_PV_HEAD = 64 * BI_STRIDE;
static_assert(SC3_PV_OFF + 4 * SC3_PV_HEAD <= MISC_OFF && GC3_XCH_OFF + 512 <= MISC_OFF, "mixer LDS maps");
__device__ __forceinline__ void ssd_c3_unit(Ctx& C, int l, int unit) {
    const int g = unit & 7, bc = unit >> 3; const size_t row0 = (size_t)bc * SSD_L;
    const int tid = C.tid, lane = C.lane, w = C.wave, c = lane & 15, hq = lane >> 4;
    LAS float* acs = (LAS float*)C.lds; LAS float* dts = acs + 512;
    LAS unsigned char* Ximg = C.lds + SC3_X_OFF; LAS unsigned char* PVimg = C.lds + SC3_PV_OFF;
    const bf16* PROJ = (const bf16*)(C.ws + WS_PROJ); const bf16* XBC = (const bf16*)(C.ws + WS_XBC); const float* DT = (const float*)(C.ws + WS_DT); const float* ACS = (const float*)(C.ws + WS_ACS);
    const bf16* PV = (const bf16*)(C.ws + WS_PV); bf16* Y = (bf16*)(C.ws + WS_Y);
    const int tl = 16 * w + c; const size_t row = row0 + tl;
    __syncthreads();
    { const int t = tid >> 2, hh = tid & 3; const float a0 = ACS[(row0 + t) * SSD_H + 4 * g + hh], d0 = DT[(row0 + t) * SSD_H + 4 * g + hh];
      const bf16* pvb = PV + ((size_t)bc * SSD_H + 4 * g) * 8192;
      v4u tx[8], tp[8];
#pragma unroll
      for (int it = 0; it < 8; ++it) { const int idx = tid + NTHR * it, t2 = idx >> 5, cg = idx & 31; tx[it] = *(const GAS v4u*)(XBC + (row0 + t2) * SSD_CD + g * 256 + 8 * cg); }
#pragma unroll
      for (int it = 0; it < 8; ++it) { const int idx = tid + NTHR * it; tp[it] = *(const GAS v4u*)(pvb + (size_t)idx * 8); }
      acs[(tid & 3) * 128 + (tid >> 2)] = a0; dts[(tid & 3) * 128 + (tid >> 2)] = d0;
#pragma unroll
      for (int it = 0; it < 8; ++it) { const int idx = tid + NTHR * it, t2 = idx >> 5, cg = idx & 31; *(LAS v4u*)(Ximg + t2 * XI_STRIDE + 16 * cg) = tx[it]; }
#pragma unroll
      for (int it = 0; it < 8; ++it) { const int idx = tid + NTHR * it, pr = idx >> 4, cg = idx & 15; *(LAS v4u*)(PVimg + pr * BI_STRIDE + 16 * cg) = tp[it]; } }
    bf16x8 cf[4];
#pragma unroll
    for (int ks = 0; ks < 4; ++ks) cf[ks] = gfrag(XBC + row0 * SSD_CD + 3072 + g * 128, SSD_CD, 16 * w, 32 * ks, lane);
    f32x4 cb[8];
#pragma unroll
    for (int st = 0; st < 8; ++st) { f32x4 a = (f32x4){0.f, 0.f, 0.f, 0.f};
        if (st <= w) {
#pragma unroll
            for (int ks = 0; ks < 4; ++ks) a = mfma16(gfrag(XBC + row0 * SSD_CD + 2048 + g * 128, SSD_CD, 16 * st, 32 * ks, lane), cf[ks], a);
        }
        cb[st] = a; }
    __syncthreads();
    v2u yk[4][4];
    float ssq = 0.f;
#pragma unroll
    for (int hh = 0; hh < 4; ++hh) {
        v2u zz[4];
#pragma unroll
        for (int pt = 0; pt < 4; ++pt) zz[pt] = *(const GAS v2u*)(PROJ + row * DINP + C_Z + g * 256 + hh * 64 + 16 * pt + 4 * hq);
        const float acs_l = acs[hh * 128 + tl], el = __expf(acs_l);
        f32x4 ya[4];
#pragma unroll
        for (int pt = 0; pt < 4; ++pt) ya[pt] = (f32x4){0.f, 0.f, 0.f, 0.f};
#pragma unroll
        for (int ks = 0; ks < 4; ++ks)
#pragma unroll
            for (int pt = 0; pt < 4; ++pt) ya[pt] = mfma16(*(const LAS bf16x8*)(PVimg + (hh * 64 + 16 * pt + c) * BI_STRIDE + (32 * ks + 8 * hq) * 2), cf[ks], ya[pt]);
#pragma unroll
        for (int pt = 0; pt < 4; ++pt) ya[pt] = ya[pt] * el;
#pragma unroll
        for (int ks2 = 0; ks2 < 4; ++ks2) {
            if (2 * ks2 <= w) {
                f32x4 lm[2];
#pragma unroll
                for (int t2 = 0; t2 < 2; ++t2) { const int s0 = 32 * ks2 + 16 * t2 + 4 * hq; const f32x4 as4 = *(const LAS f32x4*)(acs + hh * 128 + s0), dt4 = *(const LAS f32x4*)(dts + hh * 128 + s0);
#pragma unroll
                    for (int r = 0; r < 4; ++r) { const float d = fminf(acs_l - as4[r], 0.f); lm[t2][r] = (s0 + r <= tl) ? cb[2 * ks2 + t2][r] * __expf(d) * dt4[r] : 0.f; } }
                const bf16x8 pf = pack8(lm[0], lm[1]);
#pragma unroll
                for (int pt = 0; pt < 4; ++pt) ya[pt] = mfma16(trfrag(Ximg, XI_STRIDE, 32 * ks2 + 4 * hq, 32 * ks2 + 16 + 4 * hq, hh * 64 + 16 * pt, lane), pf, ya[pt]);
            }
        }
        const float Dh = C.in[I_SSD_D][l * SSD_H + 4 * g + hh];
#pragma unroll
        for (int pt = 0; pt < 4; ++pt) { const int col = hh * 64 + 16 * pt + 4 * hq; const v2u xw = *(const LAS v2u*)(Ximg + tl * XI_STRIDE + col * 2); const v2u z2 = zz[pt];
            f32x4 v; v.x = (ya[pt].x + Dh * bflo(xw.x)) * silu_f(bflo(z2.x)); v.y = (ya[pt].y + Dh * bfhi(xw.x)) * silu_f(bfhi(z2.x)); v.z = (ya[pt].z + Dh * bflo(xw.y)) * silu_f(bflo(z2.y)); v.w = (ya[pt].w + Dh * bfhi(xw.y)) * silu_f(bfhi(z2.y));
            { v2u pk; pk.x = pk2(v.x, v.y); pk.y = pk2(v.z, v.w); yk[hh][pt] = pk; } ssq += (v.x * v.x + v.y * v.y) + (v.z * v.z + v.w * v.w); }
    }
    ssq = xsum4(ssq);
    const float rstd = 1.f / sqrtf(ssq * (1.f / 256.f) + EPS);
    const float* ssd_norm = C.in[I_SSD_NORM] + (size_t)l * SSD_W + g * 256;
#pragma unroll
    for (int hh = 0; hh < 4; ++hh)
#pragma unroll
        for (int pt = 0; pt < 4; ++pt) { const int col = hh * 64 + 16 * pt + 4 * hq; const f32x4 gn = *(const GAS f32x4*)(ssd_norm + col); const f32x4 v = (f32x4){bflo(yk[hh][pt].x), bfhi(yk[hh][pt].x), bflo(yk[hh][pt].y), bfhi(yk[hh][pt].y)};
            v2u ow; ow.x = pk2(v.x * rstd * gn.x, v.y * rstd * gn.y); ow.y = pk2(v.z * rstd * gn.z, v.w * rstd * gn.w); *(GAS v2u*)(Y + row * DM + g * 256 + col) = ow; }
}

__device__ __forceinline__ void mix_c1_phase(Ctx& C, int l) {
    for (int u = C.bid; u < N_SSD_CU; u += C.G) ssd_c1_unit(C, u);
    for (int u = C.bid; u < N_GLA_CU; u += C.G) gla_c1_unit(C, u);
    for (int u = C.bid; u < N_SWA_UNITS; u += C.G) swa_unit_mfma(C, l, u);
}
__device__ __forceinline__ void mix_c3_phase(Ctx& C, int l) {
    for (int u = C.bid; u < N_SSD_CU; u += C.G) ssd_c3_unit(C, l, u);
    for (int u = C.bid; u < N_GLA_CU; u += C.G) gla_c3_unit(C, l, u);
}

__device__ __forceinline__ void act_fixup_phase(Ctx& C, int l) {
    bf16* ACT = (bf16*)(C.ws + WS_ACT); const float* HTG = (const float*)(C.ws + WS_HTG); const float* HTU = (const float*)(C.ws + WS_HTU); const float* HBG = (const float*)(C.ws + WS_HBG);
    const float* cw = C.in[I_FFN_CONV_W] + (size_t)l * 3 * DFF; const float* cb = C.in[I_FFN_CONV_B] + (size_t)l * DFF;
    constexpr int NC4 = DFF / 4, NIT = (M / 64) * 2 * NC4;
    for (int it = C.bid * NTHR + C.tid; it < NIT; it += C.G * NTHR) {
        const int c4 = it % NC4, ri = it / NC4, i = ri & 1, blk = ri >> 1, c0 = 4 * c4; const bool first = (blk % (SEQ / 64)) == 0;
        const f32x4 z4 = (f32x4){0.f, 0.f, 0.f, 0.f};
        const f32x4 g0 = *(const GAS f32x4*)(HTG + ((size_t)blk * 2 + i) * DFF + c0), up = *(const GAS f32x4*)(HTU + ((size_t)blk * 2 + i) * DFF + c0);
        const f32x4 pb1 = first ? z4 : *(const GAS f32x4*)(HBG + ((size_t)(blk - 1) * 2 + 1) * DFF + c0), pb0 = first ? z4 : *(const GAS f32x4*)(HBG + ((size_t)(blk - 1) * 2 + 0) * DFF + c0);
        const f32x4 g1 = i ? *(const GAS f32x4*)(HTG + ((size_t)blk * 2 + 0) * DFF + c0) : pb1, g2 = i ? pb1 : pb0;
        const f32x4 w0 = *(const GAS f32x4*)(cw + c0), w1 = *(const GAS f32x4*)(cw + DFF + c0), w2 = *(const GAS f32x4*)(cw + 2 * DFF + c0), bb = *(const GAS f32x4*)(cb + c0);
        f32x4 o;
#pragma unroll
        for (int e = 0; e < 4; ++e) { const float gc = bb[e] + w0[e] * g2[e] + w1[e] * g1[e] + w2[e] * g0[e]; o[e] = silu_f(gc) * up[e]; }
        v2u ow; ow.x = pk2(o.x, o.y); ow.y = pk2(o.z, o.w); *(GAS v2u*)(ACT + (size_t)(64 * blk + i) * DFF + c0) = ow;
    }
}

constexpr int PH_PER_LAYER = 11, PH_FINAL = DEPTH * PH_PER_LAYER, N_PHASES = PH_FINAL + 1;
#ifndef WGM_DOWN
#define WGM_DOWN 4
#endif
#ifndef MK_ONE_LAUNCH
#define MK_ONE_LAUNCH 1
#endif
__global__ void __launch_bounds__(NTHR, 2) fwd_kernel(Args args) {
    extern __shared__ __attribute__((aligned(16))) unsigned char lds[];
    Ctx C;
    C.lds = (LAS unsigned char*)lds;
    C.tid = threadIdx.x; C.lane = C.tid & 63; C.wave = __builtin_amdgcn_readfirstlane(C.tid >> 6);
    C.G = gridDim.x; C.bid = blockIdx.x;
    C.in = args.in; C.out = args.out; C.ws = args.ws;
    volatile LAS unsigned* MISC = (volatile LAS unsigned*)(C.lds + MISC_OFF);
    for (int u = C.tid; u < (LDS_BYTES - MISC_OFF) / 4; u += NTHR) ((LAS unsigned*)(C.lds + MISC_OFF))[u] = 0u;
    __syncthreads();
    gu32* ctl = (gu32*)(args.ws + WS_CTL);
    XcdBarrier bar = xcd_barrier_post((unsigned*)(ctl + CW_BAR) + args.li * XCD_BAR_WORDS, MISC + 8);
    const int lo = args.ph_lo, hi = args.ph_hi;
#define IN(k) (lo <= (k) && (k) < hi)
#define SEAM(k) do { if (IN(k) && IN((k) + 1)) xcd_barrier(bar); } while (0)
    float* xres = args.out;
    bf16* H = (bf16*)(args.ws + WS_H);
#define LAYER_BODY(l) do { \
        const int pb = l * PH_PER_LAYER; \
        const float* xin = (l == 0) ? args.in[I_X] : (const float*)xres; \
        if (IN(pb + 0)) { convert_weights(C, l); rmsnorm_phase(C, xin, args.in[I_ATTN_NORM] + (size_t)l * DM, H); } \
        SEAM(pb + 0); \
        if (IN(pb + 1)) { \
            pg8::Gemm g{H, (const bf16*)(args.ws + WS_WIN), M, DINP, DM}; pg8::StaticOrder S; S.init(M, DINP, C.G, C.bid); \
            pg8::EpiProjConv E{(bf16*)(args.ws + WS_PROJ), DINP, (bf16*)(args.ws + WS_XBC), args.in[I_SSD_CONV_W] + (size_t)l * 4 * SSD_CD, args.in[I_SSD_CONV_B] + (size_t)l * SSD_CD, (float*)(args.ws + WS_XHT), (float*)(args.ws + WS_XHB)}; \
            pg8::gemm_phase<pg8::EpiProjConv, pg8::StaticOrder, true, true>(C.lds, g, S, E); \
        } \
        SEAM(pb + 1); \
        if (IN(pb + 2)) prep_phase(C, l); \
        SEAM(pb + 2); \
        if (IN(pb + 3)) mix_c1_phase(C, l); \
        SEAM(pb + 3); \
        if (IN(pb + 4)) scan_phase(C); \
        SEAM(pb + 4); \
        if (IN(pb + 5)) mix_c3_phase(C, l); \
        SEAM(pb + 5); \
        if (IN(pb + 6)) { \
            pg8::Gemm g{(const bf16*)(args.ws + WS_Y), (const bf16*)(args.ws + WS_WOUT), M, DM, DM}; pg8::StaticOrder S; S.init(M, DM, C.G, C.bid); \
            pg8::EpiRes E{xin, xres, DM}; \
            pg8::gemm_phase<pg8::EpiRes, pg8::StaticOrder, true, true>(C.lds, g, S, E); \
        } \
        SEAM(pb + 6); \
        if (IN(pb + 7)) rmsnorm_phase(C, xres, args.in[I_FFN_NORM] + (size_t)l * DM, H); \
        SEAM(pb + 7); \
        if (IN(pb + 8)) { \
            pg8::Gemm g{H, (const bf16*)(args.ws + WS_WGU), M, DGU, DM}; pg8::StaticOrder S; S.init(M, DGU, C.G, C.bid); \
            pg8::EpiGateUp E{(bf16*)(args.ws + WS_ACT), args.in[I_FFN_CONV_W] + (size_t)l * 3 * DFF, args.in[I_FFN_CONV_B] + (size_t)l * DFF, (float*)(args.ws + WS_HTG), (float*)(args.ws + WS_HTU), (float*)(args.ws + WS_HBG), DFF}; \
            pg8::gemm_phase<pg8::EpiGateUp, pg8::StaticOrder, true, true>(C.lds, g, S, E); \
        } \
        SEAM(pb + 8); \
        if (IN(pb + 9)) act_fixup_phase(C, l); \
        SEAM(pb + 9); \
        if (IN(pb + 10)) { \
            pg8::Gemm g{(const bf16*)(args.ws + WS_ACT), (const bf16*)(args.ws + WS_WDN), M, DM, DFF}; pg8::StaticOrder S; S.init(M, DM, C.G, C.bid, WGM_DOWN); \
            pg8::EpiRes E{xres, xres, DM}; \
            pg8::gemm_phase<pg8::EpiRes, pg8::StaticOrder, true, true>(C.lds, g, S, E); \
        } \
        SEAM(pb + 10); \
     \
    } while (0)
    LAYER_BODY(0);
    LAYER_BODY(1);
#undef LAYER_BODY
    if (IN(PH_FINAL)) final_norm_phase(C, xres, args.in[I_FINAL_NORM]);
#undef IN
#undef SEAM
}

extern "C" void kernel_launch(void* const* d_in, const int* in_sizes, int n_in, void* d_out, int out_size, void* d_ws, size_t ws_size, hipStream_t stream) {
    static int grid = 0;
    if (grid == 0) {
        if (n_in != N_IN || out_size != M * DM || ws_size < WS_END) { fprintf(stderr, "kernel_launch: unexpected shapes (n_in %d, out %d, ws %zu < %zu)\n", n_in, out_size, ws_size, (size_t)WS_END); grid = -1; return; }
        int dev = 0, cus = 0, per_cu = 0;
        if (hipGetDevice(&dev) != hipSuccess || hipDeviceGetAttribute(&cus, hipDeviceAttributeMultiprocessorCount, dev) != hipSuccess) { grid = -1; return; }
        if (hipFuncSetAttribute((const void*)fwd_kernel, hipFuncAttributeMaxDynamicSharedMemorySize, LDS_BYTES) != hipSuccess) { fprintf(stderr, "kernel_launch: hipFuncSetAttribute failed\n"); grid = -1; return; }
        if (hipOccupancyMaxActiveBlocksPerMultiprocessor(&per_cu, (const void*)fwd_kernel, NTHR, LDS_BYTES) != hipSuccess || per_cu < 1) { fprintf(stderr, "kernel_launch: occupancy query says %d\n", per_cu); (void)hipGetLastError(); grid = -1; return; }
        grid = cus;
    }
    if (grid < 0) return;
    constexpr size_t kZero = (size_t)(CW_BAR + (MK_ONE_LAUNCH ? 1 : N_PHASES) * XCD_BAR_WORDS) * sizeof(unsigned);
    static_assert(kZero <= CTL_BYTES, "control region");
    if (hipMemsetAsync((char*)d_ws + WS_CTL, 0, kZero, stream) != hipSuccess) return;
    Args a{};
    for (int i = 0; i < N_IN; ++i) a.in[i] = (const float*)d_in[i];
    a.out = (float*)d_out; a.ws = (unsigned char*)d_ws; a.pad = 0;
#if MK_ONE_LAUNCH
    a.ph_lo = 0; a.ph_hi = N_PHASES; a.li = 0;
    hipLaunchKernelGGL(fwd_kernel, dim3(grid), dim3(NTHR), LDS_BYTES, stream, a);
#else
    for (int p = 0; p < N_PHASES; ++p) { a.ph_lo = p; a.ph_hi = p + 1; a.li = p;
        hipLaunchKernelGGL(fwd_kernel, dim3(grid), dim3(NTHR), LDS_BYTES, stream, a); }
#endif
}
```

Baseline: 11.77 ms.

## Keep residual in bf16, stage SWA Q/K in LDS, split weight conversion, pipeline mixers

The residual stream is now stored in a bf16 workspace buffer rather than fp32 in the output, using new bf16 residual epilogues and bf16 rmsnorm/final-norm phases. This halves residual traffic but adds rounding error that accumulates across layers. SWA attention now stages Q and K tiles in LDS instead of gathering fragments from global memory, and the SSD/GLA chunk phases use software-pipelined load/stage/compute with nontemporal loads. Weight conversion is split into slices that overlap with the prep and act-fixup phases, with block halves alternating order. The DPP conv shifts are simplified, and the workspace layout is compacted.

```diff
diff --git a/kernel.hip b/kernel.hip
--- a/kernel.hip
+++ b/kernel.hip
@@ -49,6 +49,7 @@
     }
 };
 template <int CTRL> __device__ __forceinline__ float dpp_old(float old, float v) { return __int_as_float(__builtin_amdgcn_update_dpp(__float_as_int(old), __float_as_int(v), CTRL, 0xf, 0xf, false)); }
+template <int CTRL> __device__ __forceinline__ float dpp_ror(float v) { return __int_as_float(__builtin_amdgcn_mov_dpp(__float_as_int(v), CTRL, 0xf, 0xf, true)); }
 struct EpiGateUp {
     static constexpr bool PERM = true, AFTER_DRAIN = false;
     bf16_t* ACT; const float* cw; const float* cb; float* HTG; float* HTU; float* HBG; int dff;
@@ -68,8 +69,8 @@
 #pragma unroll
                 for (int n = 0; n < 2; ++n)
 #pragma unroll
-                    for (int e = 0; e < 4; ++e) { const int k = 4 * n + e; const float g0 = acc[ai][0][m][n][e], up = acc[ai][1][m][n][e]; const float gp = m > 0 ? acc[ai][0][m > 0 ? m - 1 : 0][n][e] : 0.f;
-                        const float g1 = dpp_old<0x111>(dpp_old<0x121>(0.f, gp), g0), g2 = dpp_old<0x112>(dpp_old<0x122>(0.f, gp), g0);
+                    for (int e = 0; e < 4; ++e) { const int k = 4 * n + e; const float g0 = acc[ai][0][m][n][e], up = acc[ai][1][m][n][e]; const float gp = acc[ai][0][m > 0 ? m - 1 : 0][n][e];
+                        const float g1 = dpp_ror<0x121>(m > 0 && fr == 15 ? gp : g0), g2 = dpp_ror<0x122>(m > 0 && fr >= 14 ? gp : g0);
                         const float gc = bb[k] + w0[k] * g2 + w1[k] * g1 + w2[k] * g0; o[k] = gc * __builtin_amdgcn_rcpf(1.f + __expf(-gc)) * up; }
                 u32x4 w; w.x = cvt_pk_bf16(o[0], o[1]); w.y = cvt_pk_bf16(o[2], o[3]); w.z = cvt_pk_bf16(o[4], o[5]); w.w = cvt_pk_bf16(o[6], o[7]);
                 if (!(m == 0 && fr < 2)) __builtin_nontemporal_store(w, (u32x4*)(ACT + (size_t)row * dff + j0));
@@ -117,8 +118,8 @@
 #pragma unroll
                     for (int n = 0; n < 2; ++n)
 #pragma unroll
-                        for (int e = 0; e < 4; ++e) { const int k = 4 * n + e; const float x0 = acc[ai][bj][m][n][e]; const float xp = m > 0 ? acc[ai][bj][m > 0 ? m - 1 : 0][n][e] : 0.f;
-                            const float x1 = dpp_old<0x111>(dpp_old<0x121>(0.f, xp), x0), x2 = dpp_old<0x112>(dpp_old<0x122>(0.f, xp), x0), x3 = dpp_old<0x113>(dpp_old<0x123>(0.f, xp), x0);
+                        for (int e = 0; e < 4; ++e) { const int k = 4 * n + e; const float x0 = acc[ai][bj][m][n][e]; const float xp = acc[ai][bj][m > 0 ? m - 1 : 0][n][e];
+                            const float x1 = dpp_ror<0x121>(m > 0 && fr == 15 ? xp : x0), x2 = dpp_ror<0x122>(m > 0 && fr >= 14 ? xp : x0), x3 = dpp_ror<0x123>(m > 0 && fr >= 13 ? xp : x0);
                             const float a = bb[k] + wv[0][k] * x3 + wv[1][k] * x2 + wv[2][k] * x1 + wv[3][k] * x0; o[k] = a * __builtin_amdgcn_rcpf(1.f + __expf(-a)); }
                     u32x4 w; w.x = cvt_pk_bf16(o[0], o[1]); w.y = cvt_pk_bf16(o[2], o[3]); w.z = cvt_pk_bf16(o[4], o[5]); w.w = cvt_pk_bf16(o[6], o[7]);
                     if (!(m == 0 && fr < 3)) __builtin_nontemporal_store(w, (u32x4*)(XBC + (size_t)row * 4096 + c0));
@@ -142,6 +143,26 @@
                 for (int bj = 0; bj < 2; ++bj)
 #pragma unroll
                     for (int n = 0; n < 2; ++n) { const f32x4 bs = *(const f32x4*)(base + off + bj * HALF + n * 16); *(f32x4*)(out + off + bj * HALF + n * 16) = bs + acc[ai][bj][m][n]; } }
+    }
+};
+template <bool BASE_F32> struct EpiResB {
+    static constexpr bool PERM = true, AFTER_DRAIN = false;
+    const void* base; bf16_t* out; int ldc;
+    __device__ __forceinline__ void operator()(const f32x4 (&acc)[2][2][4][2], const Unit& u, int wr, int wc, int fr, int fq) const {
+        const int row0 = u.pm * BM + wr * 64 + fr, col0 = u.pn * BM + wc * 32 + 8 * fq;
+#pragma unroll
+        for (int ai = 0; ai < 2; ++ai)
+#pragma unroll
+            for (int m = 0; m < 4; ++m) { const size_t off = (size_t)(row0 + ai * HALF + m * 16) * ldc + col0;
+#pragma unroll
+                for (int bj = 0; bj < 2; ++bj) { f32x4 b0, b1;
+                    if (BASE_F32) { const float* bp = (const float*)base + off + bj * HALF; b0 = *(const f32x4*)bp; b1 = *(const f32x4*)(bp + 4); }
+                    else { const u32x4 w = *(const u32x4*)((const bf16_t*)base + off + bj * HALF);
+                        b0 = (f32x4){__uint_as_float(w.x << 16), __uint_as_float(w.x & 0xffff0000u), __uint_as_float(w.y << 16), __uint_as_float(w.y & 0xffff0000u)};
+                        b1 = (f32x4){__uint_as_float(w.z << 16), __uint_as_float(w.z & 0xffff0000u), __uint_as_float(w.w << 16), __uint_as_float(w.w & 0xffff0000u)}; }
+                    const f32x4 o0 = b0 + acc[ai][bj][m][0], o1 = b1 + acc[ai][bj][m][1];
+                    u32x4 ow; ow.x = cvt_pk_bf16(o0[0], o0[1]); ow.y = cvt_pk_bf16(o0[2], o0[3]); ow.z = cvt_pk_bf16(o1[0], o1[1]); ow.w = cvt_pk_bf16(o1[2], o1[3]);
+                    *(u32x4*)(out + off + bj * HALF) = ow; } }
     }
 };
 template <class Epi, class Sched, bool ALIGN_EPI = false, bool SP2 = false>
@@ -292,15 +313,16 @@
 constexpr size_t WS_DEC = WS_R + 524 * MiB;
 constexpr size_t WS_GDEC = WS_R + 525 * MiB;
 constexpr size_t WS_ST = WS_R + 528 * MiB;
-constexpr size_t WS_PV = WS_R + 656 * MiB;
-constexpr size_t WS_GST = WS_R + 720 * MiB;
-constexpr size_t WS_GPV = WS_R + 848 * MiB;
-constexpr size_t WS_OSWA = WS_R + 912 * MiB;
-constexpr size_t WS_Y = WS_R + 976 * MiB;
-constexpr size_t WS_ACT = WS_R + 688 * MiB;
-constexpr size_t WS_HTG = WS_R + 1032 * MiB, WS_HTU = WS_R + 1054 * MiB, WS_HBG = WS_R + 1076 * MiB;
-constexpr size_t WS_XHT = WS_R + 504 * MiB, WS_XHB = WS_R + 1104 * MiB;
-constexpr size_t WS_END = WS_R + 1120 * MiB;
+constexpr size_t WS_PV = WS_R + 592 * MiB;
+constexpr size_t WS_GST = WS_R + 656 * MiB;
+constexpr size_t WS_GPV = WS_R + 720 * MiB;
+constexpr size_t WS_OSWA = WS_R + 784 * MiB;
+constexpr size_t WS_Y = WS_R + 816 * MiB;
+constexpr size_t WS_XHT = WS_R + 504 * MiB, WS_XHB = WS_R + 944 * MiB;
+constexpr size_t WS_XB = WS_R + 956 * MiB;
+constexpr size_t WS_ACT = WS_R;
+constexpr size_t WS_HTG = WS_R + 344 * MiB, WS_HTU = WS_R + 366 * MiB, WS_HBG = WS_R + 388 * MiB;
+constexpr size_t WS_END = WS_R + 1084 * MiB;
 static_assert(DEPTH == 2 && (size_t)DINP * DM * 2 == 86 * MiB && (size_t)DGU * DM * 2 == 172 * MiB && (size_t)M * DINP * 2 == 344 * MiB , "ws map");
 constexpr int CW_BAR = 4096;
 
@@ -441,24 +463,27 @@
         v4u o; o.x = s[0 ^ ps]; o.y = s[1 ^ ps]; o.z = s[2 ^ ps]; o.w = s[3 ^ ps];
         *(GAS v4u*)(t.dst + (size_t)n * t.K + 8 * ch) = o; }
 }
-__device__ __forceinline__ void convert_weights(Ctx& C, int l) {
+__device__ __forceinline__ void convert_weights(Ctx& C, int l, int lo, int hi) {
     LAS unsigned* T = (LAS unsigned*)C.lds;
-    int it = C.bid; if (it >= CV_NITEMS) return;
-    TItem cur = titem_decode(C, l, it); f32x4 va[8], vb[8];
-    titem_load(cur, va, C.wave, C.lane);
-    for (;;) {
-        int nx = it + C.G; TItem tn = cur; const bool hn = nx < CV_NITEMS;
-        if (hn) { tn = titem_decode(C, l, nx); titem_load(tn, vb, C.wave, C.lane); }
-        titem_store(cur, va, T, C.tid, C.wave, C.lane);
-        if (!hn) break;
-        nx += C.G; const bool hn2 = nx < CV_NITEMS; TItem t2 = tn;
-        if (hn2) { t2 = titem_decode(C, l, nx); titem_load(t2, va, C.wave, C.lane); }
-        titem_store(tn, vb, T, C.tid, C.wave, C.lane);
-        if (!hn2) break;
-        cur = t2; it = nx;
-    }
-    __syncthreads();
-}
+    int it = lo + C.bid;
+    if (it < hi) {
+        TItem cur = titem_decode(C, l, it); f32x4 va[8], vb[8];
+        titem_load(cur, va, C.wave, C.lane);
+        for (;;) {
+            int nx = it + C.G; TItem tn = cur; const bool hn = nx < hi;
+            if (hn) { tn = titem_decode(C, l, nx); titem_load(tn, vb, C.wave, C.lane); }
+            titem_store(cur, va, T, C.tid, C.wave, C.lane);
+            if (!hn) break;
+            nx += C.G; const bool hn2 = nx < hi; TItem t2 = tn;
+            if (hn2) { t2 = titem_decode(C, l, nx); titem_load(t2, va, C.wave, C.lane); }
+            titem_store(tn, vb, T, C.tid, C.wave, C.lane);
+            if (!hn2) break;
+            cur = t2; it = nx;
+        }
+    }
+    __syncthreads();
+}
+constexpr int CV_DN_LO = CV_NITEMS - 86 * 32, CV_UP_LO = CV_DN_LO - 32 * 86, CV_A_ITEMS = CV_UP_LO;
 __device__ __forceinline__ float row_ssq(const f32x4 (&v)[16]) { float ss = 0.f;
 #pragma unroll
     for (int j = 0; j < 16; ++j) ss += (v[j].x * v[j].x + v[j].y * v[j].y) + (v[j].z * v[j].z + v[j].w * v[j].w);
@@ -481,20 +506,45 @@
             if (h2) { v2u p; p.x = pk2(v1[j].x * r1 * g.x, v1[j].y * r1 * g.y); p.y = pk2(v1[j].z * r1 * g.z, v1[j].w * r1 * g.w); o1[64 * j] = p; } }
     }
 }
-__device__ __forceinline__ void final_norm_phase(Ctx& C, float* X, const float* w) {
+__device__ __forceinline__ float row_ssq8(const v4u (&v)[8]) { float ss = 0.f;
+#pragma unroll
+    for (int j = 0; j < 8; ++j) { const float a0 = bflo(v[j].x), a1 = bfhi(v[j].x), a2 = bflo(v[j].y), a3 = bfhi(v[j].y), a4 = bflo(v[j].z), a5 = bfhi(v[j].z), a6 = bflo(v[j].w), a7 = bfhi(v[j].w);
+        ss += ((a0 * a0 + a1 * a1) + (a2 * a2 + a3 * a3)) + ((a4 * a4 + a5 * a5) + (a6 * a6 + a7 * a7)); }
+    return ss; }
+__device__ __forceinline__ void rmsnorm_phase_b(Ctx& C, const bf16* X, const float* w, bf16* H) {
     const int gw = C.bid * NWAVES + C.wave, NGW = C.G * NWAVES, lane = C.lane;
-    const GAS f32x4* wr = (const GAS f32x4*)w + lane;
     for (int m = gw; m < M; m += 2 * NGW) {
         const int m2 = m + NGW; const bool h2 = m2 < M;
-        GAS f32x4* x0 = (GAS f32x4*)(X + (size_t)m * DM) + lane; GAS f32x4* x1 = (GAS f32x4*)(X + (size_t)(h2 ? m2 : m) * DM) + lane;
-        f32x4 v0[16], v1[16];
-#pragma unroll
-        for (int j = 0; j < 16; ++j) v0[j] = x0[64 * j];
-#pragma unroll
-        for (int j = 0; j < 16; ++j) v1[j] = x1[64 * j];
-        const float r0 = 1.f / sqrtf(wave_sum(row_ssq(v0)) * (1.f / DM) + EPS), r1 = 1.f / sqrtf(wave_sum(row_ssq(v1)) * (1.f / DM) + EPS);
-#pragma unroll
-        for (int j = 0; j < 16; ++j) { const f32x4 g = wr[64 * j]; x0[64 * j] = v0[j] * r0 * g; if (h2) x1[64 * j] = v1[j] * r1 * g; }
+        const GAS v4u* x0 = (const GAS v4u*)(X + (size_t)m * DM) + lane; const GAS v4u* x1 = (const GAS v4u*)(X + (size_t)(h2 ? m2 : m) * DM) + lane;
+        v4u v0[8], v1[8];
+#pragma unroll
+        for (int j = 0; j < 8; ++j) v0[j] = x0[64 * j];
+#pragma unroll
+        for (int j = 0; j < 8; ++j) v1[j] = x1[64 * j];
+        const float r0 = 1.f / sqrtf(wave_sum(row_ssq8(v0)) * (1.f / DM) + EPS), r1 = 1.f / sqrtf(wave_sum(row_ssq8(v1)) * (1.f / DM) + EPS);
+        GAS v4u* o0 = (GAS v4u*)(H + (size_t)m * DM) + lane; GAS v4u* o1 = (GAS v4u*)(H + (size_t)m2 * DM) + lane;
+#pragma unroll
+        for (int j = 0; j < 8; ++j) { const f32x4 g0 = *(const GAS f32x4*)(w + 512 * j + 8 * lane), g1 = *(const GAS f32x4*)(w + 512 * j + 8 * lane + 4);
+            { const v4u x = v0[j]; v4u o; o.x = pk2(bflo(x.x) * r0 * g0.x, bfhi(x.x) * r0 * g0.y); o.y = pk2(bflo(x.y) * r0 * g0.z, bfhi(x.y) * r0 * g0.w); o.z = pk2(bflo(x.z) * r0 * g1.x, bfhi(x.z) * r0 * g1.y); o.w = pk2(bflo(x.w) * r0 * g1.z, bfhi(x.w) * r0 * g1.w); o0[64 * j] = o; }
+            if (h2) { const v4u x = v1[j]; v4u o; o.x = pk2(bflo(x.x) * r1 * g0.x, bfhi(x.x) * r1 * g0.y); o.y = pk2(bflo(x.y) * r1 * g0.z, bfhi(x.y) * r1 * g0.w); o.z = pk2(bflo(x.z) * r1 * g1.x, bfhi(x.z) * r1 * g1.y); o.w = pk2(bflo(x.w) * r1 * g1.z, bfhi(x.w) * r1 * g1.w); o1[64 * j] = o; } }
+    }
+}
+__device__ __forceinline__ void final_norm_phase(Ctx& C, const bf16* X, const float* w, float* OUT) {
+    const int gw = C.bid * NWAVES + C.wave, NGW = C.G * NWAVES, lane = C.lane;
+    for (int m = gw; m < M; m += 2 * NGW) {
+        const int m2 = m + NGW; const bool h2 = m2 < M;
+        const GAS v4u* x0 = (const GAS v4u*)(X + (size_t)m * DM) + lane; const GAS v4u* x1 = (const GAS v4u*)(X + (size_t)(h2 ? m2 : m) * DM) + lane;
+        v4u v0[8], v1[8];
+#pragma unroll
+        for (int j = 0; j < 8; ++j) v0[j] = x0[64 * j];
+#pragma unroll
+        for (int j = 0; j < 8; ++j) v1[j] = x1[64 * j];
+        const float r0 = 1.f / sqrtf(wave_sum(row_ssq8(v0)) * (1.f / DM) + EPS), r1 = 1.f / sqrtf(wave_sum(row_ssq8(v1)) * (1.f / DM) + EPS);
+        float* o0 = OUT + (size_t)m * DM + 8 * lane; float* o1 = OUT + (size_t)m2 * DM + 8 * lane;
+#pragma unroll
+        for (int j = 0; j < 8; ++j) { const f32x4 g0 = *(const GAS f32x4*)(w + 512 * j + 8 * lane), g1 = *(const GAS f32x4*)(w + 512 * j + 8 * lane + 4);
+            { const v4u x = v0[j]; *(GAS f32x4*)(o0 + 512 * j) = (f32x4){bflo(x.x) * r0 * g0.x, bfhi(x.x) * r0 * g0.y, bflo(x.y) * r0 * g0.z, bfhi(x.y) * r0 * g0.w}; *(GAS f32x4*)(o0 + 512 * j + 4) = (f32x4){bflo(x.z) * r0 * g1.x, bfhi(x.z) * r0 * g1.y, bflo(x.w) * r0 * g1.z, bfhi(x.w) * r0 * g1.w}; }
+            if (h2) { const v4u x = v1[j]; *(GAS f32x4*)(o1 + 512 * j) = (f32x4){bflo(x.x) * r1 * g0.x, bfhi(x.x) * r1 * g0.y, bflo(x.y) * r1 * g0.z, bfhi(x.y) * r1 * g0.w}; *(GAS f32x4*)(o1 + 512 * j + 4) = (f32x4){bflo(x.z) * r1 * g1.x, bfhi(x.z) * r1 * g1.y, bflo(x.w) * r1 * g1.z, bfhi(x.w) * r1 * g1.w}; } }
     }
 }
 
@@ -512,39 +562,49 @@
 __device__ __forceinline__ float xsum4(float v) { v += __shfl_xor(v, 16); v += __shfl_xor(v, 32); return v; }
 __device__ __forceinline__ float xmax4(float v) { v = fmaxf(v, __shfl_xor(v, 16)); v = fmaxf(v, __shfl_xor(v, 32)); return v; }
 
+constexpr int SWA_QSTRIDE = 528;
 constexpr int SWA_VSTRIDE = 144;
 constexpr int SWA_V_BYTES = 192 * SWA_VSTRIDE;
 __device__ __forceinline__ void swa_unit_mfma(Ctx& C, int l, int unit) {
     const int b = unit >> 7, qb = unit & 127, q0 = qb * 64;
     const int tid = C.tid, lane = C.lane, w = C.wave, c = lane & 15, hq = lane >> 4;
     LAS unsigned char* Vimg = C.lds;
-    LAS float* tb = (LAS float*)(C.lds + 30720);
-    LAS float* ssqx = (LAS float*)(C.lds + 30720 + 12288);
-    const bf16* PROJ = (const bf16*)(C.ws + WS_PROJ); float* OSWA = (float*)(C.ws + WS_OSWA); bf16* Y = (bf16*)(C.ws + WS_Y);
+    LAS unsigned char* Kimg = C.lds + 30720;
+    LAS float* tb = (LAS float*)(C.lds + 61440);
+    LAS float* ssqx = (LAS float*)(C.lds + 61440 + 12288);
+    LAS unsigned char* Qimg = C.lds + 75776;
+    const bf16* PROJ = (const bf16*)(C.ws + WS_PROJ); bf16* OSWA = (bf16*)(C.ws + WS_OSWA); bf16* Y = (bf16*)(C.ws + WS_Y);
     const bf16* Pb = PROJ + (size_t)b * SEQ * DINP;
     __syncthreads();
     for (int i = tid; i < 16 * 192; i += NTHR) { const int hd = i / 192, x = i % 192, dist = x - 32; tb[i] = (dist >= 0 && dist < 128) ? C.in[I_REL_BIAS][T5_BUCKET[dist] * SWA_H + hd] : 0.f; }
-    if (tid < 16 * 9) *(LAS v4u*)(Vimg + (192 + tid / 9) * SWA_VSTRIDE + 16 * (tid % 9)) = (v4u){0u, 0u, 0u, 0u};
+    if (tid < 16 * 9) { *(LAS v4u*)(Vimg + (192 + tid / 9) * SWA_VSTRIDE + 16 * (tid % 9)) = (v4u){0u, 0u, 0u, 0u}; *(LAS v4u*)(Kimg + (192 + tid / 9) * SWA_VSTRIDE + 16 * (tid % 9)) = (v4u){0u, 0u, 0u, 0u}; }
     const int g = w >> 1, qhalf = w & 1;
     float ssq0 = 0.f, ssq1 = 0.f;
     for (int kvh = 0; kvh < 4; ++kvh) {
         const int head = kvh * 4 + g;
         __syncthreads();
-#pragma unroll
-        for (int it = 0; it < 3; ++it) { const int idx = tid + NTHR * it, j = idx >> 3, cg = idx & 7; int s = q0 - 128 + j; s = s < 0 ? 0 : s;
-            const v4u v = *(const GAS v4u*)(Pb + (size_t)s * DINP + C_SV + kvh * 64 + 8 * cg); *(LAS v4u*)(Vimg + j * SWA_VSTRIDE + 16 * cg) = v; }
+        { v4u tv[3], tk[3], tq[4];
+#pragma unroll
+          for (int it = 0; it < 4; ++it) { const int idx = tid + NTHR * it, t = idx >> 5, cg = idx & 31; tq[it] = __builtin_nontemporal_load((const GAS v4u*)(Pb + (size_t)(q0 + t) * DINP + C_SQ + kvh * 256 + 8 * cg)); }
+#pragma unroll
+          for (int it = 0; it < 3; ++it) { const int idx = tid + NTHR * it, j = idx >> 3, cg = idx & 7; int s = q0 - 128 + j; s = s < 0 ? 0 : s;
+              tv[it] = __builtin_nontemporal_load((const GAS v4u*)(Pb + (size_t)s * DINP + C_SV + kvh * 64 + 8 * cg)); tk[it] = __builtin_nontemporal_load((const GAS v4u*)(Pb + (size_t)s * DINP + C_SK + kvh * 64 + 8 * cg)); }
+#pragma unroll
+          for (int it = 0; it < 3; ++it) { const int idx = tid + NTHR * it, j = idx >> 3, cg = idx & 7; *(LAS v4u*)(Vimg + j * SWA_VSTRIDE + 16 * cg) = tv[it]; *(LAS v4u*)(Kimg + j * SWA_VSTRIDE + 16 * cg) = tk[it]; }
+#pragma unroll
+          for (int it = 0; it < 4; ++it) { const int idx = tid + NTHR * it, t = idx >> 5, cg = idx & 31; *(LAS v4u*)(Qimg + t * SWA_QSTRIDE + 16 * cg) = tq[it]; } }
         __syncthreads();
         const float sink = C.in[I_SWA_SINKS][l * SWA_H + head];
 #pragma nounroll
         for (int qt = 0; qt < 2; ++qt) {
             const int j0 = 32 * qhalf + 16 * qt;
-            const bf16x8 qf0 = gfrag(Pb + C_SQ + head * 64, DINP, q0 + j0, 0, lane), qf1 = gfrag(Pb + C_SQ + head * 64, DINP, q0 + j0, 32, lane);
+            const LAS unsigned char* qp = Qimg + (j0 + c) * SWA_QSTRIDE + (g * 64 + 8 * hq) * 2;
+            const bf16x8 qf0 = *(const LAS bf16x8*)qp, qf1 = *(const LAS bf16x8*)(qp + 64);
             f32x4 sacc[10];
 #pragma unroll
             for (int kt = 0; kt < 10; ++kt) {
-                int srow = q0 - 128 + j0 + 16 * kt + c; srow = srow < 0 ? 0 : srow; srow = srow > q0 + 63 ? q0 + 63 : srow;
-                const bf16* kp = Pb + (size_t)srow * DINP + C_SK + kvh * 64 + 8 * hq;
-                const bf16x8 k0 = *(const GAS bf16x8*)kp, k1 = *(const GAS bf16x8*)(kp + 32);
+                const LAS unsigned char* kp = Kimg + (j0 + 16 * kt + c) * SWA_VSTRIDE + 16 * hq;
+                const bf16x8 k0 = *(const LAS bf16x8*)kp, k1 = *(const LAS bf16x8*)(kp + 64);
                 f32x4 a = (f32x4){0.f, 0.f, 0.f, 0.f}; a = mfma16(k0, qf0, a); a = mfma16(k1, qf1, a); sacc[kt] = a;
             }
             float mx = sink;
@@ -568,9 +628,10 @@
             for (int ks = 0; ks < 5; ++ks) { const bf16x8 pf = pack8(sacc[2 * ks], sacc[2 * ks + 1]);
 #pragma unroll
                 for (int dt = 0; dt < 4; ++dt) oacc[dt] = mfma16(trfrag(Vimg, SWA_VSTRIDE, j0 + 32 * ks + 4 * hq, j0 + 32 * ks + 16 + 4 * hq, 16 * dt, lane), pf, oacc[dt]); }
-            float sq = 0.f; float* op = OSWA + (size_t)(b * SEQ + q0 + j0 + c) * SWA_W + head * 64 + 4 * hq;
-#pragma unroll
-            for (int dt = 0; dt < 4; ++dt) { const f32x4 o = oacc[dt] * inv; sq += (o.x * o.x + o.y * o.y) + (o.z * o.z + o.w * o.w); *(GAS f32x4*)(op + 16 * dt) = o; }
+            float sq = 0.f; bf16* op = OSWA + (size_t)(b * SEQ + q0 + j0 + c) * SWA_W + head * 64 + 4 * hq;
+#pragma unroll
+            for (int dt = 0; dt < 4; ++dt) { const f32x4 o = oacc[dt] * inv; v2u pk; pk.x = pk2(o.x, o.y); pk.y = pk2(o.z, o.w);
+                const float r0 = bflo(pk.x), r1 = bfhi(pk.x), r2 = bflo(pk.y), r3 = bfhi(pk.y); sq += (r0 * r0 + r1 * r1) + (r2 * r2 + r3 * r3); *(GAS v2u*)(op + 16 * dt) = pk; }
             if (qt == 0) ssq0 += sq; else ssq1 += sq;
         }
     }
@@ -587,7 +648,7 @@
 #pragma unroll
         for (int kvh = 0; kvh < 4; ++kvh)
 #pragma unroll
-            for (int dt = 0; dt < 4; ++dt) { const int col = (kvh * 4 + g) * 64 + 16 * dt + 4 * hq; const f32x4 o = *(const GAS f32x4*)(OSWA + row * SWA_W + col); const f32x4 gn = *(const GAS f32x4*)(swa_norm + col);
+            for (int dt = 0; dt < 4; ++dt) { const int col = (kvh * 4 + g) * 64 + 16 * dt + 4 * hq; const v2u pk = *(const GAS v2u*)(OSWA + row * SWA_W + col); const f32x4 o = (f32x4){bflo(pk.x), bfhi(pk.x), bflo(pk.y), bfhi(pk.y)}; const f32x4 gn = *(const GAS f32x4*)(swa_norm + col);
                 v2u ow; ow.x = pk2(o.x * rstd * gn.x, o.y * rstd * gn.y); ow.y = pk2(o.z * rstd * gn.z, o.w * rstd * gn.w); *(GAS v2u*)(Y + row * DM + 2048 + col) = ow; } }
 }
 
@@ -631,28 +692,42 @@
           v2u ow; ow.x = pk2(o.x, o.y); ow.y = pk2(o.z, o.w); *(GAS v2u*)(XBC + (size_t)(64 * blk + i) * SSD_CD + c0) = ow;
       } }
     { LAS float* glr = (LAS float*)C.lds;
+      LAS float* segtot = glr + 1024;
       bf16* QD = (bf16*)(C.ws + WS_QD); bf16* KI = (bf16*)(C.ws + WS_KI); float* GDEC = (float*)(C.ws + WS_GDEC);
-      const float* w_gate = C.in[I_GLA_W_GATE] + (size_t)l * 16 * GLA_KT; const float bgv = C.in[I_GLA_B_GATE][l * GLA_KT + tid];
-      float wg[16];
-#pragma unroll
-      for (int r = 0; r < 16; ++r) wg[r] = w_gate[r * GLA_KT + tid];
+      const float* w_gate = C.in[I_GLA_W_GATE] + (size_t)l * 16 * GLA_KT; const int seg = tid >> 7, c0 = 4 * (tid & 127);
       for (int ck = C.bid; ck < BATCH * GLA_NC; ck += C.G) {
           const size_t row0 = (size_t)ck * GLA_L;
           __syncthreads();
           if (tid < 128) { const int t = tid >> 1, hf = tid & 1; const v4u r = *(const GAS v4u*)(PROJ + (row0 + t) * DINP + C_GLR + 8 * hf);
               *(LAS f32x4*)(glr + t * 16 + 8 * hf) = (f32x4){bflo(r.x), bfhi(r.x), bflo(r.y), bfhi(r.y)}; *(LAS f32x4*)(glr + t * 16 + 8 * hf + 4) = (f32x4){bflo(r.z), bfhi(r.z), bflo(r.w), bfhi(r.w)}; }
+          f32x4 cum[16];
+          { f32x4 wg[16]; const f32x4 bg4 = *(const GAS f32x4*)(C.in[I_GLA_B_GATE] + l * GLA_KT + c0);
+#pragma unroll
+            for (int r = 0; r < 16; ++r) wg[r] = *(const GAS f32x4*)(w_gate + r * GLA_KT + c0);
+            __syncthreads();
+            f32x4 run = (f32x4){0.f, 0.f, 0.f, 0.f};
+#pragma unroll
+            for (int t = 0; t < 16; ++t) { f32x4 z = bg4;
+#pragma unroll
+                for (int r4 = 0; r4 < 4; ++r4) { const f32x4 gv = *(const LAS f32x4*)(glr + (16 * seg + t) * 16 + 4 * r4); z += wg[4 * r4] * gv.x + wg[4 * r4 + 1] * gv.y + wg[4 * r4 + 2] * gv.z + wg[4 * r4 + 3] * gv.w; }
+#pragma unroll
+                for (int e = 0; e < 4; ++e) { const float ls = fminf(z[e], 0.f) - __logf(1.f + __expf(-fabsf(z[e]))); run[e] += ls * 0.0625f; }
+                cum[t] = run; }
+            *(LAS f32x4*)(segtot + seg * 512 + c0) = run; }
+          v2u rq[16], rk[16];
+#pragma unroll
+          for (int t = 0; t < 16; ++t) { rq[t] = *(const GAS v2u*)(PROJ + (row0 + 16 * seg + t) * DINP + C_GQ + c0); rk[t] = *(const GAS v2u*)(PROJ + (row0 + 16 * seg + t) * DINP + C_GK + c0); }
           __syncthreads();
-          float cum = 0.f;
-#pragma unroll 8
-          for (int t = 0; t < GLA_L; ++t) {
-              const float qv = bf1(PROJ[(row0 + t) * DINP + C_GQ + tid]), kv = bf1(PROJ[(row0 + t) * DINP + C_GK + tid]);
-              float z = bgv;
-#pragma unroll
-              for (int r4 = 0; r4 < 4; ++r4) { const f32x4 gv = *(const LAS f32x4*)(glr + t * 16 + 4 * r4); z += gv.x * wg[4 * r4] + gv.y * wg[4 * r4 + 1] + gv.z * wg[4 * r4 + 2] + gv.w * wg[4 * r4 + 3]; }
-              const float ls = fminf(z, 0.f) - __logf(1.f + __expf(-fabsf(z))); cum += ls * 0.0625f;
-              QD[(row0 + t) * GLA_KT + tid] = (bf16)f2bf(qv * 0.08838834764831845f * __expf(cum)); KI[(row0 + t) * GLA_KT + tid] = (bf16)f2bf(kv * __expf(-cum));
-          }
-          GDEC[(size_t)ck * GLA_KT + tid] = __expf(cum);
+          f32x4 off = (f32x4){0.f, 0.f, 0.f, 0.f}, tot = off;
+#pragma unroll
+          for (int sg = 0; sg < 4; ++sg) { const f32x4 v = *(const LAS f32x4*)(segtot + sg * 512 + c0); tot += v; if (sg < seg) off += v; }
+#pragma unroll
+          for (int t = 0; t < 16; ++t) { const f32x4 cc = cum[t] + off; const size_t o = (row0 + 16 * seg + t) * GLA_KT + c0;
+              const float e0 = __expf(cc.x), e1 = __expf(cc.y), e2 = __expf(cc.z), e3 = __expf(cc.w), i0 = __expf(-cc.x), i1 = __expf(-cc.y), i2 = __expf(-cc.z), i3 = __expf(-cc.w);
+              v2u oq, ok; oq.x = pk2(bflo(rq[t].x) * 0.08838834764831845f * e0, bfhi(rq[t].x) * 0.08838834764831845f * e1); oq.y = pk2(bflo(rq[t].y) * 0.08838834764831845f * e2, bfhi(rq[t].y) * 0.08838834764831845f * e3);
+              ok.x = pk2(bflo(rk[t].x) * i0, bfhi(rk[t].x) * i1); ok.y = pk2(bflo(rk[t].y) * i2, bfhi(rk[t].y) * i3);
+              *(GAS v2u*)(QD + o) = oq; *(GAS v2u*)(KI + o) = ok; }
+          if (seg == 3) *(GAS f32x4*)(GDEC + (size_t)ck * GLA_KT + c0) = (f32x4){__expf(tot.x), __expf(tot.y), __expf(tot.z), __expf(tot.w)};
       } }
 }
 
@@ -664,12 +739,46 @@
     __syncthreads();
     { const int cg = tid & 15; const f32x4 d0 = *(const GAS f32x4*)(GDEC + (size_t)ck * GLA_KT + h * 128 + 8 * cg), d1 = *(const GAS f32x4*)(GDEC + (size_t)ck * GLA_KT + h * 128 + 8 * cg + 4);
 #pragma unroll
-      for (int it = 0; it < 2; ++it) { const int t = (tid + NTHR * it) >> 4; const v4u r = *(const GAS v4u*)(KI + (row0 + t) * GLA_KT + h * 128 + 8 * cg);
+      for (int it = 0; it < 2; ++it) { const int t = (tid + NTHR * it) >> 4; const v4u r = __builtin_nontemporal_load((const GAS v4u*)(KI + (row0 + t) * GLA_KT + h * 128 + 8 * cg));
           v4u o; o.x = pk2(bflo(r.x) * d0.x, bfhi(r.x) * d0.y); o.y = pk2(bflo(r.y) * d0.z, bfhi(r.y) * d0.w); o.z = pk2(bflo(r.z) * d1.x, bfhi(r.z) * d1.y); o.w = pk2(bflo(r.w) * d1.z, bfhi(r.w) * d1.w);
           *(LAS v4u*)(KEimg + t * BI_STRIDE + 16 * cg) = o; } }
 #pragma unroll
-    for (int it = 0; it < 4; ++it) { const int idx = tid + NTHR * it, t = idx >> 5, cg = idx & 31; *(LAS v4u*)(Vimg + t * XI_STRIDE + 16 * cg) = *(const GAS v4u*)(PROJ + (row0 + t) * DINP + C_GV + h * 256 + 8 * cg); }
-    __syncthreads();
+    for (int it = 0; it < 4; ++it) { const int idx = tid + NTHR * it, t = idx >> 5, cg = idx & 31; *(LAS v4u*)(Vimg + t * XI_STRIDE + 16 * cg) = __builtin_nontemporal_load((const GAS v4u*)(PROJ + (row0 + t) * DINP + C_GV + h * 256 + 8 * cg)); }
+    __syncthreads();
+    f32x4 acc[16];
+#pragma unroll
+    for (int nt = 0; nt < 16; ++nt) acc[nt] = (f32x4){0.f, 0.f, 0.f, 0.f};
+#pragma unroll
+    for (int ks = 0; ks < 2; ++ks) { const bf16x8 af = trfrag(KEimg, BI_STRIDE, 32 * ks + 8 * hq, 32 * ks + 8 * hq + 4, 16 * w, lane);
+#pragma unroll
+        for (int nt = 0; nt < 16; ++nt) acc[nt] = mfma16(af, trfrag(Vimg, XI_STRIDE, 32 * ks + 8 * hq, 32 * ks + 8 * hq + 4, 16 * nt, lane), acc[nt]); }
+    bf16* gp = GST + (size_t)unit * 32768 + 16 * w + 4 * hq;
+#pragma unroll
+    for (int nt = 0; nt < 16; ++nt) { v2u o; o.x = pk2(acc[nt].x, acc[nt].y); o.y = pk2(acc[nt].z, acc[nt].w); *(GAS v2u*)(gp + (size_t)(16 * nt + c) * 128) = o; }
+}
+
+struct GlaC1Pre { v4u ki[2], vv[4]; f32x4 d0, d1; };
+__device__ __forceinline__ void gla_c1_load(Ctx& C, int unit, GlaC1Pre& p) {
+    const int h = unit & 3, ck = unit >> 2, tid = C.tid, cg = tid & 15; const size_t row0 = (size_t)ck * GLA_L;
+    const bf16* PROJ = (const bf16*)(C.ws + WS_PROJ); const bf16* KI = (const bf16*)(C.ws + WS_KI); const float* GDEC = (const float*)(C.ws + WS_GDEC);
+    p.d0 = *(const GAS f32x4*)(GDEC + (size_t)ck * GLA_KT + h * 128 + 8 * cg); p.d1 = *(const GAS f32x4*)(GDEC + (size_t)ck * GLA_KT + h * 128 + 8 * cg + 4);
+#pragma unroll
+    for (int it = 0; it < 2; ++it) { const int t = (tid + NTHR * it) >> 4; p.ki[it] = __builtin_nontemporal_load((const GAS v4u*)(KI + (row0 + t) * GLA_KT + h * 128 + 8 * cg)); }
+#pragma unroll
+    for (int it = 0; it < 4; ++it) { const int idx = tid + NTHR * it, t = idx >> 5, c2 = idx & 31; p.vv[it] = __builtin_nontemporal_load((const GAS v4u*)(PROJ + (row0 + t) * DINP + C_GV + h * 256 + 8 * c2)); }
+}
+__device__ __forceinline__ void gla_c1_stage(Ctx& C, const GlaC1Pre& p) {
+    const int tid = C.tid, cg = tid & 15; LAS unsigned char* KEimg = C.lds; LAS unsigned char* Vimg = C.lds + 64 * BI_STRIDE;
+#pragma unroll
+    for (int it = 0; it < 2; ++it) { const int t = (tid + NTHR * it) >> 4; const v4u r = p.ki[it]; const f32x4 d0 = p.d0, d1 = p.d1;
+        v4u o; o.x = pk2(bflo(r.x) * d0.x, bfhi(r.x) * d0.y); o.y = pk2(bflo(r.y) * d0.z, bfhi(r.y) * d0.w); o.z = pk2(bflo(r.z) * d1.x, bfhi(r.z) * d1.y); o.w = pk2(bflo(r.w) * d1.z, bfhi(r.w) * d1.w);
+        *(LAS v4u*)(KEimg + t * BI_STRIDE + 16 * cg) = o; }
+#pragma unroll
+    for (int it = 0; it < 4; ++it) { const int idx = tid + NTHR * it, t = idx >> 5, c2 = idx & 31; *(LAS v4u*)(Vimg + t * XI_STRIDE + 16 * c2) = p.vv[it]; }
+}
+__device__ __forceinline__ void gla_c1_compute(Ctx& C, int unit) {
+    const int lane = C.lane, w = C.wave, c = lane & 15, hq = lane >> 4;
+    LAS unsigned char* KEimg = C.lds; LAS unsigned char* Vimg = C.lds + 64 * BI_STRIDE; bf16* GST = (bf16*)(C.ws + WS_GST);
     f32x4 acc[16];
 #pragma unroll
     for (int nt = 0; nt < 16; ++nt) acc[nt] = (f32x4){0.f, 0.f, 0.f, 0.f};
@@ -685,24 +794,48 @@
 __device__ __forceinline__ void scan_phase(Ctx& C) {
     const bf16* GST = (const bf16*)(C.ws + WS_GST); bf16* GPV = (bf16*)(C.ws + WS_GPV); const float* GDEC = (const float*)(C.ws + WS_GDEC);
     const bf16* ST = (const bf16*)(C.ws + WS_ST); bf16* PV = (bf16*)(C.ws + WS_PV); const float* DEC = (const float*)(C.ws + WS_DEC);
-    constexpr int N_G = BATCH * 4 * 256 * 64, N_S = BATCH * SSD_H * 64 * 32;
-    for (int it = C.bid * NTHR + C.tid; it < N_S; it += C.G * NTHR) {
-        const int n4 = it & 31, p = (it >> 5) & 63, h = (it >> 11) & 31, b = it >> 16;
-        f32x4 run = (f32x4){0.f, 0.f, 0.f, 0.f};
-#pragma unroll 8
-        for (int c = 0; c < SSD_NC; ++c) { const size_t u = (size_t)(b * SSD_NC + c) * SSD_H + h; const size_t off = u * 8192 + p * 128 + 4 * n4;
-            const v2u xr = *(const GAS v2u*)(ST + off); const f32x4 x = (f32x4){bflo(xr.x), bfhi(xr.x), bflo(xr.y), bfhi(xr.y)}; const float d = DEC[u];
-            v2u o; o.x = pk2(run.x, run.y); o.y = pk2(run.z, run.w); *(GAS v2u*)(PV + off) = o;
-            run = run * d + x; }
-    }
-    for (int it = C.bid * NTHR + C.tid; it < N_G; it += C.G * NTHR) {
-        const int k2 = it & 63, v = (it >> 6) & 255, h = (it >> 14) & 3, b = it >> 16;
-        float r0 = 0.f, r1 = 0.f;
-#pragma unroll 8
-        for (int c = 0; c < GLA_NC; ++c) { const size_t ck = (size_t)(b * GLA_NC + c); const size_t off = (ck * 4 + h) * 32768 + v * 128 + 2 * k2;
-            const unsigned xr = *(const GAS unsigned*)(GST + off); const f32x2c d = *(const GAS f32x2c*)(GDEC + ck * GLA_KT + h * 128 + 2 * k2);
-            *(GAS unsigned*)(GPV + off) = pk2(r0, r1);
-            r0 = r0 * d.x + bflo(xr); r1 = r1 * d.y + bfhi(xr); }
+    constexpr int N_S = BATCH * SSD_H * 64 * 16, N_G = BATCH * 4 * 256 * 32;
+    for (int it = C.bid * NTHR + C.tid; it < N_S + N_G; it += C.G * NTHR) {
+        if (it < N_S) {
+            const int n8 = it & 15, p = (it >> 4) & 63, h = (it >> 10) & 31, b = it >> 15;
+            const size_t base = ((size_t)(b * SSD_NC) * SSD_H + h) * 8192 + p * 128 + 8 * n8;
+            const float* dp = DEC + (size_t)(b * SSD_NC) * SSD_H + h;
+            f32x4 ra = (f32x4){0.f, 0.f, 0.f, 0.f}, rb = ra;
+            v4u xa[8], xb[8]; float da[8], db[8];
+#define SCAN_S_LOAD(X, D, c0) _Pragma("unroll") for (int j = 0; j < 8; ++j) { X[j] = __builtin_nontemporal_load((const GAS v4u*)(ST + base + (size_t)((c0) + j) * (SSD_H * 8192))); D[j] = dp[((c0) + j) * SSD_H]; }
+#define SCAN_S_PROC(X, D, c0) _Pragma("unroll") for (int j = 0; j < 8; ++j) { v4u o; o.x = pk2(ra.x, ra.y); o.y = pk2(ra.z, ra.w); o.z = pk2(rb.x, rb.y); o.w = pk2(rb.z, rb.w); \
+                *(GAS v4u*)(PV + base + (size_t)((c0) + j) * (SSD_H * 8192)) = o; \
+                ra = ra * D[j] + (f32x4){bflo(X[j].x), bfhi(X[j].x), bflo(X[j].y), bfhi(X[j].y)}; rb = rb * D[j] + (f32x4){bflo(X[j].z), bfhi(X[j].z), bflo(X[j].w), bfhi(X[j].w)}; }
+            SCAN_S_LOAD(xa, da, 0)
+#pragma unroll 1
+            for (int c0 = 0; c0 < SSD_NC; c0 += 16) {
+                SCAN_S_LOAD(xb, db, c0 + 8)
+                SCAN_S_PROC(xa, da, c0)
+                if (c0 + 16 < SSD_NC) { SCAN_S_LOAD(xa, da, c0 + 16) }
+                SCAN_S_PROC(xb, db, c0 + 8)
+            }
+#undef SCAN_S_LOAD
+#undef SCAN_S_PROC
+        } else {
+            const int ig = it - N_S, k4 = ig & 31, v = (ig >> 5) & 255, h = (ig >> 13) & 3, b = ig >> 15;
+            const size_t base = ((size_t)(b * GLA_NC) * 4 + h) * 32768 + v * 128 + 4 * k4;
+            const float* dp = GDEC + (size_t)(b * GLA_NC) * GLA_KT + h * 128 + 4 * k4;
+            f32x4 r = (f32x4){0.f, 0.f, 0.f, 0.f};
+            v2u xa[8], xb[8]; f32x4 da[8], db[8];
+#define SCAN_G_LOAD(X, D, c0) _Pragma("unroll") for (int j = 0; j < 8; ++j) { X[j] = __builtin_nontemporal_load((const GAS v2u*)(GST + base + (size_t)((c0) + j) * (4 * 32768))); D[j] = *(const GAS f32x4*)(dp + (size_t)((c0) + j) * GLA_KT); }
+#define SCAN_G_PROC(X, D, c0) _Pragma("unroll") for (int j = 0; j < 8; ++j) { v2u o; o.x = pk2(r.x, r.y); o.y = pk2(r.z, r.w); *(GAS v2u*)(GPV + base + (size_t)((c0) + j) * (4 * 32768)) = o; \
+                r = r * D[j] + (f32x4){bflo(X[j].x), bfhi(X[j].x), bflo(X[j].y), bfhi(X[j].y)}; }
+            SCAN_G_LOAD(xa, da, 0)
+#pragma unroll 1
+            for (int c0 = 0; c0 < GLA_NC; c0 += 16) {
+                SCAN_G_LOAD(xb, db, c0 + 8)
+                SCAN_G_PROC(xa, da, c0)
+                if (c0 + 16 < GLA_NC) { SCAN_G_LOAD(xa, da, c0 + 16) }
+                SCAN_G_PROC(xb, db, c0 + 8)
+            }
+#undef SCAN_G_LOAD
+#undef SCAN_G_PROC
+        }
     }
 }
 
@@ -717,9 +850,9 @@
     { const bf16* gpv = GPV + (size_t)unit * 32768;
       v4u tv[4], tg[8];
 #pragma unroll
-      for (int it = 0; it < 4; ++it) { const int idx = tid + NTHR * it, t = idx >> 5, cg = idx & 31; tv[it] = *(const GAS v4u*)(PROJ + (row0 + t) * DINP + C_GV + h * 256 + 8 * cg); }
-#pragma unroll
-      for (int it = 0; it < 8; ++it) { const int idx = tid + NTHR * it; tg[it] = *(const GAS v4u*)(gpv + (size_t)idx * 8); }
+      for (int it = 0; it < 4; ++it) { const int idx = tid + NTHR * it, t = idx >> 5, cg = idx & 31; tv[it] = __builtin_nontemporal_load((const GAS v4u*)(PROJ + (row0 + t) * DINP + C_GV + h * 256 + 8 * cg)); }
+#pragma unroll
+      for (int it = 0; it < 8; ++it) { const int idx = tid + NTHR * it; tg[it] = __builtin_nontemporal_load((const GAS v4u*)(gpv + (size_t)idx * 8)); }
 #pragma unroll
       for (int it = 0; it < 4; ++it) { const int idx = tid + NTHR * it, t = idx >> 5, cg = idx & 31; *(LAS v4u*)(Vimg + t * XI_STRIDE + 16 * cg) = tv[it]; }
 #pragma unroll
@@ -729,7 +862,7 @@
     for (int ks = 0; ks < 4; ++ks) qf[ks] = gfrag(QD + row0 * GLA_KT + h * 128, GLA_KT, 16 * lt, 32 * ks, lane);
     v2u ggv[8];
 #pragma unroll
-    for (int vt = 0; vt < 8; ++vt) ggv[vt] = *(const GAS v2u*)(PROJ + row * DINP + C_GG + h * 256 + 16 * (8 * vh + vt) + 4 * hq);
+    for (int vt = 0; vt < 8; ++vt) ggv[vt] = __builtin_nontemporal_load((const GAS v2u*)(PROJ + row * DINP + C_GG + h * 256 + 16 * (8 * vh + vt) + 4 * hq));
     f32x4 att[4];
 #pragma unroll
     for (int st = 0; st < 4; ++st) { f32x4 a = (f32x4){0.f, 0.f, 0.f, 0.f};
@@ -777,12 +910,52 @@
     __syncthreads();
 #pragma unroll
     for (int it = 0; it < 8; ++it) { const int idx = tid + NTHR * it, t = idx >> 5, cg = idx & 31, hh = cg >> 3; const float wgt = __expf(acs[hh * 128 + 127] - acs[hh * 128 + t]) * dts[hh * 128 + t];
-        const v4u r = *(const GAS v4u*)(XBC + (row0 + t) * SSD_CD + g * 256 + 8 * cg);
+        const v4u r = __builtin_nontemporal_load((const GAS v4u*)(XBC + (row0 + t) * SSD_CD + g * 256 + 8 * cg));
         v4u o; o.x = pk2(bflo(r.x) * wgt, bfhi(r.x) * wgt); o.y = pk2(bflo(r.y) * wgt, bfhi(r.y) * wgt); o.z = pk2(bflo(r.z) * wgt, bfhi(r.z) * wgt); o.w = pk2(bflo(r.w) * wgt, bfhi(r.w) * wgt);
         *(LAS v4u*)(XWimg + t * XI_STRIDE + 16 * cg) = o; }
 #pragma unroll
-    for (int it = 0; it < 4; ++it) { const int idx = tid + NTHR * it, t = idx >> 4, cg = idx & 15; *(LAS v4u*)(Bimg + t * BI_STRIDE + 16 * cg) = *(const GAS v4u*)(XBC + (row0 + t) * SSD_CD + 2048 + g * 128 + 8 * cg); }
-    __syncthreads();
+    for (int it = 0; it < 4; ++it) { const int idx = tid + NTHR * it, t = idx >> 4, cg = idx & 15; *(LAS v4u*)(Bimg + t * BI_STRIDE + 16 * cg) = __builtin_nontemporal_load((const GAS v4u*)(XBC + (row0 + t) * SSD_CD + 2048 + g * 128 + 8 * cg)); }
+    __syncthreads();
+    const int hh = w >> 1, ph = w & 1;
+    f32x4 acc[8][2];
+#pragma unroll
+    for (int mt = 0; mt < 8; ++mt) { acc[mt][0] = (f32x4){0.f, 0.f, 0.f, 0.f}; acc[mt][1] = (f32x4){0.f, 0.f, 0.f, 0.f}; }
+#pragma unroll
+    for (int ks = 0; ks < 4; ++ks) { const int r0 = 32 * ks + 8 * hq;
+        const bf16x8 x0 = trfrag(XWimg, XI_STRIDE, r0, r0 + 4, hh * 64 + 32 * ph, lane), x1 = trfrag(XWimg, XI_STRIDE, r0, r0 + 4, hh * 64 + 32 * ph + 16, lane);
+#pragma unroll
+        for (int mt = 0; mt < 8; ++mt) { const bf16x8 bf = trfrag(Bimg, BI_STRIDE, r0, r0 + 4, 16 * mt, lane); acc[mt][0] = mfma16(bf, x0, acc[mt][0]); acc[mt][1] = mfma16(bf, x1, acc[mt][1]); } }
+    bf16* sp = ST + ((size_t)bc * SSD_H + 4 * g + hh) * 8192 + 4 * hq;
+#pragma unroll
+    for (int mt = 0; mt < 8; ++mt)
+#pragma unroll
+        for (int pt = 0; pt < 2; ++pt) { v2u o; o.x = pk2(acc[mt][pt].x, acc[mt][pt].y); o.y = pk2(acc[mt][pt].z, acc[mt][pt].w); *(GAS v2u*)(sp + (size_t)(32 * ph + 16 * pt + c) * 128 + 16 * mt) = o; }
+}
+
+struct SsdC1Pre { v4u tx[8], tbv[4]; float ac[8], dc[8], alast; };
+__device__ __forceinline__ void ssd_c1_load(Ctx& C, int unit, SsdC1Pre& p) {
+    const int g = unit & 7, bc = unit >> 3, tid = C.tid; const size_t row0 = (size_t)bc * SSD_L;
+    const bf16* XBC = (const bf16*)(C.ws + WS_XBC); const float* DT = (const float*)(C.ws + WS_DT); const float* ACS = (const float*)(C.ws + WS_ACS);
+    const int cg = tid & 31, hh = cg >> 3;
+    p.alast = ACS[(row0 + 127) * SSD_H + 4 * g + hh];
+#pragma unroll
+    for (int it = 0; it < 8; ++it) { const int t = (tid >> 5) + 16 * it; p.ac[it] = ACS[(row0 + t) * SSD_H + 4 * g + hh]; p.dc[it] = DT[(row0 + t) * SSD_H + 4 * g + hh];
+        p.tx[it] = __builtin_nontemporal_load((const GAS v4u*)(XBC + (row0 + t) * SSD_CD + g * 256 + 8 * cg)); }
+#pragma unroll
+    for (int it = 0; it < 4; ++it) { const int idx = tid + NTHR * it, t = idx >> 4, c2 = idx & 15; p.tbv[it] = __builtin_nontemporal_load((const GAS v4u*)(XBC + (row0 + t) * SSD_CD + 2048 + g * 128 + 8 * c2)); }
+}
+__device__ __forceinline__ void ssd_c1_stage(Ctx& C, const SsdC1Pre& p) {
+    const int tid = C.tid, cg = tid & 31; LAS unsigned char* XWimg = C.lds + 4096; LAS unsigned char* Bimg = C.lds + 4096 + 128 * XI_STRIDE;
+#pragma unroll
+    for (int it = 0; it < 8; ++it) { const int t = (tid >> 5) + 16 * it; const float wgt = __expf(p.alast - p.ac[it]) * p.dc[it]; const v4u r = p.tx[it];
+        v4u o; o.x = pk2(bflo(r.x) * wgt, bfhi(r.x) * wgt); o.y = pk2(bflo(r.y) * wgt, bfhi(r.y) * wgt); o.z = pk2(bflo(r.z) * wgt, bfhi(r.z) * wgt); o.w = pk2(bflo(r.w) * wgt, bfhi(r.w) * wgt);
+        *(LAS v4u*)(XWimg + t * XI_STRIDE + 16 * cg) = o; }
+#pragma unroll
+    for (int it = 0; it < 4; ++it) { const int idx = tid + NTHR * it, t = idx >> 4, c2 = idx & 15; *(LAS v4u*)(Bimg + t * BI_STRIDE + 16 * c2) = p.tbv[it]; }
+}
+__device__ __forceinline__ void ssd_c1_compute(Ctx& C, int unit) {
+    const int g = unit & 7, bc = unit >> 3; const int lane = C.lane, w = C.wave, c = lane & 15, hq = lane >> 4;
+    LAS unsigned char* XWimg = C.lds + 4096; LAS unsigned char* Bimg = C.lds + 4096 + 128 * XI_STRIDE; bf16* ST = (bf16*)(C.ws + WS_ST);
     const int hh = w >> 1, ph = w & 1;
     f32x4 acc[8][2];
 #pragma unroll
@@ -814,9 +987,9 @@
       const bf16* pvb = PV + ((size_t)bc * SSD_H + 4 * g) * 8192;
       v4u tx[8], tp[8];
 #pragma unroll
-      for (int it = 0; it < 8; ++it) { const int idx = tid + NTHR * it, t2 = idx >> 5, cg = idx & 31; tx[it] = *(const GAS v4u*)(XBC + (row0 + t2) * SSD_CD + g * 256 + 8 * cg); }
-#pragma unroll
-      for (int it = 0; it < 8; ++it) { const int idx = tid + NTHR * it; tp[it] = *(const GAS v4u*)(pvb + (size_t)idx * 8); }
+      for (int it = 0; it < 8; ++it) { const int idx = tid + NTHR * it, t2 = idx >> 5, cg = idx & 31; tx[it] = __builtin_nontemporal_load((const GAS v4u*)(XBC + (row0 + t2) * SSD_CD + g * 256 + 8 * cg)); }
+#pragma unroll
+      for (int it = 0; it < 8; ++it) { const int idx = tid + NTHR * it; tp[it] = __builtin_nontemporal_load((const GAS v4u*)(pvb + (size_t)idx * 8)); }
       acs[(tid & 3) * 128 + (tid >> 2)] = a0; dts[(tid & 3) * 128 + (tid >> 2)] = d0;
 #pragma unroll
       for (int it = 0; it < 8; ++it) { const int idx = tid + NTHR * it, t2 = idx >> 5, cg = idx & 31; *(LAS v4u*)(Ximg + t2 * XI_STRIDE + 16 * cg) = tx[it]; }
@@ -840,7 +1013,7 @@
     for (int hh = 0; hh < 4; ++hh) {
         v2u zz[4];
 #pragma unroll
-        for (int pt = 0; pt < 4; ++pt) zz[pt] = *(const GAS v2u*)(PROJ + row * DINP + C_Z + g * 256 + hh * 64 + 16 * pt + 4 * hq);
+        for (int pt = 0; pt < 4; ++pt) zz[pt] = __builtin_nontemporal_load((const GAS v2u*)(PROJ + row * DINP + C_Z + g * 256 + hh * 64 + 16 * pt + 4 * hq));
         const float acs_l = acs[hh * 128 + tl], el = __expf(acs_l);
         f32x4 ya[4];
 #pragma unroll
@@ -881,13 +1054,23 @@
 }
 
 __device__ __forceinline__ void mix_c1_phase(Ctx& C, int l) {
-    for (int u = C.bid; u < N_SSD_CU; u += C.G) ssd_c1_unit(C, u);
-    for (int u = C.bid; u < N_GLA_CU; u += C.G) gla_c1_unit(C, u);
-    for (int u = C.bid; u < N_SWA_UNITS; u += C.G) swa_unit_mfma(C, l, u);
+    const bool swa_first = ((C.bid >> 3) & 1) != 0;
+#pragma nounroll
+    for (int pass = 0; pass < 2; ++pass) {
+        if ((pass == 0) == swa_first) {
+            for (int u = C.bid; u < N_SWA_UNITS; u += C.G) { int t_ = threadIdx.x; asm volatile("" : "+v"(t_)); C.tid = t_; C.lane = t_ & 63; swa_unit_mfma(C, l, u); }
+        } else {
+            { int u = C.bid; SsdC1Pre p; if (u < N_SSD_CU) ssd_c1_load(C, u, p);
+              while (u < N_SSD_CU) { { int t_ = threadIdx.x; asm volatile("" : "+v"(t_)); C.tid = t_; C.lane = t_ & 63; } __syncthreads(); ssd_c1_stage(C, p); __syncthreads(); const int un = u + C.G; if (un < N_SSD_CU) ssd_c1_load(C, un, p); ssd_c1_compute(C, u); u = un; } }
+            { int u = C.bid; GlaC1Pre p; if (u < N_GLA_CU) gla_c1_load(C, u, p);
+              while (u < N_GLA_CU) { { int t_ = threadIdx.x; asm volatile("" : "+v"(t_)); C.tid = t_; C.lane = t_ & 63; } __syncthreads(); gla_c1_stage(C, p); __syncthreads(); const int un = u + C.G; if (un < N_GLA_CU) gla_c1_load(C, un, p); gla_c1_compute(C, u); u = un; } }
+        }
+        { int t_ = threadIdx.x; asm volatile("" : "+v"(t_)); C.tid = t_; C.lane = t_ & 63; } __syncthreads();
+    }
 }
 __device__ __forceinline__ void mix_c3_phase(Ctx& C, int l) {
-    for (int u = C.bid; u < N_SSD_CU; u += C.G) ssd_c3_unit(C, l, u);
-    for (int u = C.bid; u < N_GLA_CU; u += C.G) gla_c3_unit(C, l, u);
+    for (int u = C.bid; u < N_SSD_CU; u += C.G) { int t_ = threadIdx.x; asm volatile("" : "+v"(t_)); C.tid = t_; C.lane = t_ & 63; ssd_c3_unit(C, l, u); }
+    for (int u = C.bid; u < N_GLA_CU; u += C.G) { int t_ = threadIdx.x; asm volatile("" : "+v"(t_)); C.tid = t_; C.lane = t_ & 63; gla_c3_unit(C, l, u); }
 }
 
 __device__ __forceinline__ void act_fixup_phase(Ctx& C, int l) {
@@ -930,47 +1113,61 @@
     const int lo = args.ph_lo, hi = args.ph_hi;
 #define IN(k) (lo <= (k) && (k) < hi)
 #define SEAM(k) do { if (IN(k) && IN((k) + 1)) xcd_barrier(bar); } while (0)
-    float* xres = args.out;
+    bf16* xb = (bf16*)(args.ws + WS_XB);
     bf16* H = (bf16*)(args.ws + WS_H);
+#define LAUNDER() do { int t_ = threadIdx.x; asm volatile("" : "+v"(t_)); C.tid = t_; C.lane = t_ & 63; } while (0)
 #define LAYER_BODY(l) do { \
         const int pb = l * PH_PER_LAYER; \
-        const float* xin = (l == 0) ? args.in[I_X] : (const float*)xres; \
-        if (IN(pb + 0)) { convert_weights(C, l); rmsnorm_phase(C, xin, args.in[I_ATTN_NORM] + (size_t)l * DM, H); } \
+        LAUNDER(); \
+        if (IN(pb + 0)) { convert_weights(C, l, 0, CV_A_ITEMS); if (l == 0) rmsnorm_phase(C, args.in[I_X], args.in[I_ATTN_NORM] + (size_t)l * DM, H); else rmsnorm_phase_b(C, xb, args.in[I_ATTN_NORM] + (size_t)l * DM, H); } \
         SEAM(pb + 0); \
+        LAUNDER(); \
         if (IN(pb + 1)) { \
             pg8::Gemm g{H, (const bf16*)(args.ws + WS_WIN), M, DINP, DM}; pg8::StaticOrder S; S.init(M, DINP, C.G, C.bid); \
             pg8::EpiProjConv E{(bf16*)(args.ws + WS_PROJ), DINP, (bf16*)(args.ws + WS_XBC), args.in[I_SSD_CONV_W] + (size_t)l * 4 * SSD_CD, args.in[I_SSD_CONV_B] + (size_t)l * SSD_CD, (float*)(args.ws + WS_XHT), (float*)(args.ws + WS_XHB)}; \
             pg8::gemm_phase<pg8::EpiProjConv, pg8::StaticOrder, true, true>(C.lds, g, S, E); \
         } \
         SEAM(pb + 1); \
-        if (IN(pb + 2)) prep_phase(C, l); \
+        LAUNDER(); \
+        if (IN(pb + 2)) {   \
+            const bool cvf = ((C.bid >> 3) & 1) != 0; \
+            _Pragma("nounroll") for (int pass = 0; pass < 2; ++pass) { if ((pass == 0) == cvf) convert_weights(C, l, CV_UP_LO, CV_DN_LO); else prep_phase(C, l); LAUNDER(); __syncthreads(); } } \
         SEAM(pb + 2); \
+        LAUNDER(); \
         if (IN(pb + 3)) mix_c1_phase(C, l); \
         SEAM(pb + 3); \
+        LAUNDER(); \
         if (IN(pb + 4)) scan_phase(C); \
         SEAM(pb + 4); \
+        LAUNDER(); \
         if (IN(pb + 5)) mix_c3_phase(C, l); \
         SEAM(pb + 5); \
+        LAUNDER(); \
         if (IN(pb + 6)) { \
             pg8::Gemm g{(const bf16*)(args.ws + WS_Y), (const bf16*)(args.ws + WS_WOUT), M, DM, DM}; pg8::StaticOrder S; S.init(M, DM, C.G, C.bid); \
-            pg8::EpiRes E{xin, xres, DM}; \
-            pg8::gemm_phase<pg8::EpiRes, pg8::StaticOrder, true, true>(C.lds, g, S, E); \
+            if constexpr ((l) == 0) { pg8::EpiResB<true> E{(const void*)args.in[I_X], xb, DM}; pg8::gemm_phase<pg8::EpiResB<true>, pg8::StaticOrder, true, true>(C.lds, g, S, E); } \
+            else { pg8::EpiResB<false> E{(const void*)xb, xb, DM}; pg8::gemm_phase<pg8::EpiResB<false>, pg8::StaticOrder, true, true>(C.lds, g, S, E); } \
         } \
         SEAM(pb + 6); \
-        if (IN(pb + 7)) rmsnorm_phase(C, xres, args.in[I_FFN_NORM] + (size_t)l * DM, H); \
+        LAUNDER(); \
+        if (IN(pb + 7)) rmsnorm_phase_b(C, xb, args.in[I_FFN_NORM] + (size_t)l * DM, H); \
         SEAM(pb + 7); \
+        LAUNDER(); \
         if (IN(pb + 8)) { \
             pg8::Gemm g{H, (const bf16*)(args.ws + WS_WGU), M, DGU, DM}; pg8::StaticOrder S; S.init(M, DGU, C.G, C.bid); \
             pg8::EpiGateUp E{(bf16*)(args.ws + WS_ACT), args.in[I_FFN_CONV_W] + (size_t)l * 3 * DFF, args.in[I_FFN_CONV_B] + (size_t)l * DFF, (float*)(args.ws + WS_HTG), (float*)(args.ws + WS_HTU), (float*)(args.ws + WS_HBG), DFF}; \
             pg8::gemm_phase<pg8::EpiGateUp, pg8::StaticOrder, true, true>(C.lds, g, S, E); \
         } \
         SEAM(pb + 8); \
-        if (IN(pb + 9)) act_fixup_phase(C, l); \
+        LAUNDER(); \
+        if (IN(pb + 9)) { const bool cvf = ((C.bid >> 3) & 1) != 0; \
+            _Pragma("nounroll") for (int pass = 0; pass < 2; ++pass) { if ((pass == 0) == cvf) convert_weights(C, l, CV_DN_LO, CV_NITEMS); else act_fixup_phase(C, l); LAUNDER(); __syncthreads(); } } \
         SEAM(pb + 9); \
+        LAUNDER(); \
         if (IN(pb + 10)) { \
             pg8::Gemm g{(const bf16*)(args.ws + WS_ACT), (const bf16*)(args.ws + WS_WDN), M, DM, DFF}; pg8::StaticOrder S; S.init(M, DM, C.G, C.bid, WGM_DOWN); \
-            pg8::EpiRes E{xres, xres, DM}; \
-            pg8::gemm_phase<pg8::EpiRes, pg8::StaticOrder, true, true>(C.lds, g, S, E); \
+            pg8::EpiResB<false> E{(const void*)xb, xb, DM}; \
+            pg8::gemm_phase<pg8::EpiResB<false>, pg8::StaticOrder, true, true>(C.lds, g, S, E); \
         } \
         SEAM(pb + 10); \
      \
@@ -978,7 +1175,8 @@
     LAYER_BODY(0);
     LAYER_BODY(1);
 #undef LAYER_BODY
-    if (IN(PH_FINAL)) final_norm_phase(C, xres, args.in[I_FINAL_NORM]);
+    LAUNDER();
+    if (IN(PH_FINAL)) final_norm_phase(C, xb, args.in[I_FINAL_NORM], args.out);
 #undef IN
 #undef SEAM
 }
```

After: 11.31 ms (median of 2 runs). 3.9% less time.
